# Kernel tuning notes

Measured on AMD Instinct MI355X. Metric: run time of the kernel, lower is better.

The kernel has to match this reference:

```python
"""Four post-norm (DeepNorm) hybrid decoder layers over a full causal sequence.

Per layer (a = DeepNorm alpha):
  x <- LN(a*x + 0.5*FFN_1(x))            first macaron half-step SwiGLU
  x <- LN(a*x + Mix(x))                  parallel head-group token mixing
  x <- LN(a*x + MemAttn(x, mem))         4-head cross-attention into 256 memory tokens
  x <- LN(a*x + 0.5*FFN_2(x))            second macaron half-step SwiGLU
Mix: ONE combined input projection whose columns are split among four head groups
  A  MoBA block-sparse attention, learned top-3 block choice (4 heads x 128)
  B  multi-head latent attention with decoupled rotary key (4 heads, v 128)
  C  native sparse attention: compressed / selected / sliding-window branches, sigmoid gates (4 heads x 128)
  D  DSA: lightweight indexer picks top-k keys per query (4 heads x 128)
Group outputs are concatenated (width 2048) and mapped by ONE output projection.

Inputs: x (BATCH, SEQ, D_MODEL) f32, mem (BATCH, 256, D_MODEL) f32, positions (BATCH, SEQ) int32,
per-layer weights stacked on a leading DEPTH axis. Output: (BATCH, SEQ, D_MODEL).
"""
import jax, jax.numpy as jnp
from jax import lax
import numpy as np

D_MODEL = 2048
BATCH = 1
SEQ = 8192
DEPTH = 4

HEAD_DIM = 128
ROPE_THETA = 10000.0
Q_CHUNK = 128
LN_EPS = 1e-5
RMS_EPS = 1e-6

MOBA_HEADS = 4
MOBA_BLOCK = 256
MOBA_TOPK = 3

MLA_HEADS = 4
MLA_Q_RANK = 512
MLA_KV_RANK = 512
MLA_NOPE = 128
MLA_ROPE = 64
MLA_V = 128

NSA_HEADS = 4
NSA_CMP_STRIDE = 16
NSA_CMP_LEN = 2 * NSA_CMP_STRIDE
NSA_SEL_BLOCK = 64
NSA_SEL_TOPK = 16
NSA_WINDOW = 512
NSA_BRANCH_KV = 6

DSA_HEADS = 4
DSA_IDX_HEADS = 16
DSA_IDX_DIM = 64
DSA_TOPK = 256

MEM_LEN = 256
MEM_HEADS = 4

D_FF = 5632
D_MIX = (MOBA_HEADS + MLA_HEADS + NSA_HEADS + DSA_HEADS) * HEAD_DIM
DN_ALPHA = (2 * DEPTH) ** 0.25
DN_BETA = (8 * DEPTH) ** -0.25

IN_SIZES = (
    MOBA_HEADS * HEAD_DIM, MOBA_HEADS * HEAD_DIM, MOBA_HEADS * HEAD_DIM,
    MLA_Q_RANK, MLA_KV_RANK, MLA_ROPE,
    NSA_HEADS * HEAD_DIM, NSA_BRANCH_KV * HEAD_DIM, 3 * NSA_HEADS,
    DSA_HEADS * HEAD_DIM, DSA_HEADS * HEAD_DIM, DSA_HEADS * HEAD_DIM,
    DSA_IDX_HEADS * DSA_IDX_DIM, DSA_IDX_DIM, DSA_IDX_HEADS,
)
D_IN = sum(IN_SIZES)


def layer_norm(x, g, b):
    xf = x.astype(jnp.float32)
    mu = jnp.mean(xf, -1, keepdims=True)
    var = jnp.mean(jnp.square(xf - mu), -1, keepdims=True)
    return ((xf - mu) * lax.rsqrt(var + LN_EPS) * g + b).astype(x.dtype)


def rms_norm(x, g):
    xf = x.astype(jnp.float32)
    return (xf * lax.rsqrt(jnp.mean(xf * xf, -1, keepdims=True) + RMS_EPS) * g).astype(x.dtype)


def rope(x, pos):
    d = x.shape[-1]
    inv = ROPE_THETA ** (-jnp.arange(0, d, 2, dtype=jnp.float32) / d)
    ang = pos.astype(jnp.float32)[..., None] * inv
    cos, sin = jnp.cos(ang)[:, :, None, :], jnp.sin(ang)[:, :, None, :]
    x1, x2 = jnp.split(x.astype(jnp.float32), 2, axis=-1)
    return jnp.concatenate([x1 * cos - x2 * sin, x1 * sin + x2 * cos], -1).astype(x.dtype)


def masked_softmax(logits, mask):
    lf = jnp.where(mask, logits.astype(jnp.float32), -jnp.inf)
    m = jnp.max(lf, -1, keepdims=True)
    m = jnp.where(jnp.isfinite(m), m, 0.0)
    e = jnp.where(mask, jnp.exp(lf - m), 0.0)
    s = jnp.sum(e, -1, keepdims=True)
    return e / jnp.where(s > 0, s, 1.0)


def to_chunks(t):
    b, s = t.shape[:2]
    return jnp.moveaxis(t.reshape((b, s // Q_CHUNK, Q_CHUNK) + t.shape[2:]), 1, 0)


def from_chunks(t):
    t = jnp.moveaxis(t, 0, 1)
    return t.reshape((t.shape[0], -1) + t.shape[3:])


def swiglu(x, w_gu, w_down):
    g, u = jnp.split(x @ w_gu, 2, axis=-1)
    return (jax.nn.silu(g) * u) @ w_down


def moba_attention(q, k, v, pos):
    """MoBA: each query keeps its own block (causal) + top-3 fully-past blocks scored by q . mean(k_block)."""
    B, S, H, D = q.shape
    q, k = rope(q, pos), rope(k, pos)
    nb = -(-S // MOBA_BLOCK)
    pad = ((0, 0), (0, nb * MOBA_BLOCK - S), (0, 0), (0, 0))
    kb = jnp.pad(k, pad).reshape(B, nb, MOBA_BLOCK, H, D).transpose(0, 3, 1, 2, 4)
    vb = jnp.pad(v, pad).reshape(B, nb, MOBA_BLOCK, H, D).transpose(0, 3, 1, 2, 4)
    k_mean = jnp.mean(kb.astype(jnp.float32), axis=3)
    n_sel = min(MOBA_TOPK, nb - 1)
    scale = D ** -0.5
    b_ix = jnp.arange(B)[:, None, None, None]
    h_ix = jnp.arange(H)[None, :, None, None]

    def block(args):
        qc, c = args
        qc = qc.transpose(0, 2, 1, 3)
        qpos = c * Q_CHUNK + jnp.arange(Q_CHUNK)
        cur = qpos[0] // MOBA_BLOCK
        k_own = lax.dynamic_index_in_dim(kb, cur, axis=2, keepdims=False)
        v_own = lax.dynamic_index_in_dim(vb, cur, axis=2, keepdims=False)
        own_pos = cur * MOBA_BLOCK + jnp.arange(MOBA_BLOCK)
        logits = [jnp.einsum('bhqd,bhkd->bhqk', qc, k_own)]
        masks = [jnp.broadcast_to(own_pos[None, :] <= qpos[:, None], (B, H, Q_CHUNK, MOBA_BLOCK))]
        if n_sel > 0:
            gate = jnp.einsum('bhqd,bhnd->bhqn', qc.astype(jnp.float32), k_mean)
            gate = jnp.where(jnp.arange(nb) < cur, gate, -jnp.inf)
            _, idx = lax.top_k(gate, n_sel)
            k_sel = kb[b_ix, h_ix, idx]
            v_sel = vb[b_ix, h_ix, idx]
            logits.append(jnp.einsum('bhqd,bhqnkd->bhqnk', qc, k_sel).reshape(B, H, Q_CHUNK, n_sel * MOBA_BLOCK))
            sel_ok = jnp.broadcast_to((idx < cur)[..., None], idx.shape + (MOBA_BLOCK,))
            masks.append(sel_ok.reshape(B, H, Q_CHUNK, n_sel * MOBA_BLOCK))
        p = masked_softmax(jnp.concatenate(logits, -1) * scale, jnp.concatenate(masks, -1)).astype(v.dtype)
        out = jnp.einsum('bhqk,bhkd->bqhd', p[..., :MOBA_BLOCK], v_own)
        if n_sel > 0:
            p_sel = p[..., MOBA_BLOCK:].reshape(B, H, Q_CHUNK, n_sel, MOBA_BLOCK)
            out = out + jnp.einsum('bhqnk,bhqnkd->bqhd', p_sel, v_sel)
        return out

    out = lax.map(block, (to_chunks(q), jnp.arange(S // Q_CHUNK)))
    return from_chunks(out).reshape(B, S, H * D)


def mla_attention(c_q, c_kv, k_rope, g_cq, g_ckv, w_uq, w_ukv, pos):
    """Multi-head latent attention: low-rank q / kv latents, decoupled shared rotary key."""
    B, S, _ = c_q.shape
    q = (rms_norm(c_q, g_cq) @ w_uq).reshape(B, S, MLA_HEADS, MLA_NOPE + MLA_ROPE)
    q_nope, q_rope = q[..., :MLA_NOPE], rope(q[..., MLA_NOPE:], pos)
    kv = (rms_norm(c_kv, g_ckv) @ w_ukv).reshape(B, S, MLA_HEADS, MLA_NOPE + MLA_V)
    k_nope, v = kv[..., :MLA_NOPE], kv[..., MLA_NOPE:]
    k_r = rope(k_rope[:, :, None, :], pos)[:, :, 0]
    scale = (MLA_NOPE + MLA_ROPE) ** -0.5
    kpos = jnp.arange(S)

    def block(args):
        qn, qr, c = args
        qpos = c * Q_CHUNK + jnp.arange(Q_CHUNK)
        logits = (jnp.einsum('bqhd,bkhd->bhqk', qn, k_nope) + jnp.einsum('bqhd,bkd->bhqk', qr, k_r)) * scale
        p = masked_softmax(logits, kpos[None, :] <= qpos[:, None]).astype(v.dtype)
        return jnp.einsum('bhqk,bkhd->bqhd', p, v)

    out = lax.map(block, (to_chunks(q_nope), to_chunks(q_rope), jnp.arange(S // Q_CHUNK)))
    return from_chunks(out).reshape(B, S, MLA_HEADS * MLA_V)


def nsa_attention(q, kv, gate_logits, cmp_pe, cmp_w1, cmp_w2, pos):
    """Native sparse attention: gated sum of compressed, selected-block and sliding-window branches."""
    B, S, H, D = q.shape
    k_cmp, v_cmp, k_slc, v_slc, k_win, v_win = (kv[:, :, i] for i in range(NSA_BRANCH_KV))
    scale = D ** -0.5
    t_pos = jnp.arange(S)

    n_cmp = S // NSA_CMP_STRIDE - 1

    def compress(t, i):
        tw = t.reshape(B, S // NSA_CMP_STRIDE, NSA_CMP_STRIDE, D)
        blocks = jnp.concatenate([tw[:, :-1], tw[:, 1:]], axis=2) + cmp_pe[i]
        return jax.nn.gelu(blocks.reshape(B, n_cmp, NSA_CMP_LEN * D) @ cmp_w1[i]) @ cmp_w2[i]

    kc, vc = compress(k_cmp, 0), compress(v_cmp, 1)
    cmp_end = jnp.arange(n_cmp) * NSA_CMP_STRIDE + NSA_CMP_LEN - 1
    p_cmp = masked_softmax(jnp.einsum('bshd,bnd->bhsn', q, kc) * scale, cmp_end[None, :] <= t_pos[:, None])
    o_cmp = jnp.einsum('bhsn,bnd->bshd', p_cmp.astype(vc.dtype), vc)

    ratio = NSA_SEL_BLOCK // NSA_CMP_STRIDE
    lead = NSA_CMP_LEN // NSA_CMP_STRIDE - 1
    n_blk = S // NSA_SEL_BLOCK
    pp = jnp.pad(jnp.sum(p_cmp, axis=1), ((0, 0), (0, 0), (lead, ratio * n_blk - n_cmp)))
    imp = sum(pp[..., r:r + ratio * n_blk:ratio] for r in range(ratio + lead))
    blk = jnp.arange(n_blk)
    cur = (t_pos // NSA_SEL_BLOCK)[:, None]
    forced = (blk == 0) | (blk == cur) | (blk == cur - 1)
    imp = jnp.where(blk > cur, -jnp.inf, jnp.where(forced, jnp.inf, imp))
    k_top = min(NSA_SEL_TOPK, n_blk)
    _, sel_idx = lax.top_k(imp, k_top)
    sel_valid = sel_idx <= cur

    q_r = rope(q, pos)
    k_slc = rope(k_slc[:, :, None], pos)[:, :, 0]
    k_win = rope(k_win[:, :, None], pos)[:, :, 0]
    ksb = k_slc.reshape(B, n_blk, NSA_SEL_BLOCK, D)
    vsb = v_slc.reshape(B, n_blk, NSA_SEL_BLOCK, D)
    kwp = jnp.pad(k_win, ((0, 0), (NSA_WINDOW, 0), (0, 0)))
    vwp = jnp.pad(v_win, ((0, 0), (NSA_WINDOW, 0), (0, 0)))
    b_ix = jnp.arange(B)[:, None, None]

    def block(args):
        qc, idx, valid, c = args
        qpos = c * Q_CHUNK + jnp.arange(Q_CHUNK)
        k_sel = ksb[b_ix, idx].reshape(B, Q_CHUNK, k_top * NSA_SEL_BLOCK, D)
        v_sel = vsb[b_ix, idx].reshape(B, Q_CHUNK, k_top * NSA_SEL_BLOCK, D)
        kpos = (idx[..., None] * NSA_SEL_BLOCK + jnp.arange(NSA_SEL_BLOCK)).reshape(B, Q_CHUNK, -1)
        m_sel = (kpos <= qpos[None, :, None]) & jnp.repeat(valid, NSA_SEL_BLOCK, axis=-1)
        p = masked_softmax(jnp.einsum('bqhd,bqkd->bhqk', qc, k_sel) * scale, m_sel[:, None])
        o_slc = jnp.einsum('bhqk,bqkd->bqhd', p.astype(v_sel.dtype), v_sel)
        start = c * Q_CHUNK
        k_w = lax.dynamic_slice_in_dim(kwp, start, NSA_WINDOW + Q_CHUNK, axis=1)
        v_w = lax.dynamic_slice_in_dim(vwp, start, NSA_WINDOW + Q_CHUNK, axis=1)
        wpos = start - NSA_WINDOW + jnp.arange(NSA_WINDOW + Q_CHUNK)
        diff = qpos[:, None] - wpos[None, :]
        m_win = (wpos[None, :] >= 0) & (diff >= 0) & (diff < NSA_WINDOW)
        p = masked_softmax(jnp.einsum('bqhd,bkd->bhqk', qc, k_w) * scale, m_win)
        o_win = jnp.einsum('bhqk,bkd->bqhd', p.astype(v_w.dtype), v_w)
        return o_slc, o_win

    o_slc, o_win = lax.map(block, (to_chunks(q_r), to_chunks(sel_idx), to_chunks(sel_valid), jnp.arange(S // Q_CHUNK)))
    o_slc, o_win = from_chunks(o_slc), from_chunks(o_win)
    g = jax.nn.sigmoid(gate_logits.astype(jnp.float32)).reshape(B, S, H, 3).astype(q.dtype)
    out = g[..., 0:1] * o_cmp + g[..., 1:2] * o_slc + g[..., 2:3] * o_win
    return out.reshape(B, S, H * D)


def dsa_attention(q, k, v, iq, ik, iw, pos):
    """DSA: indexer I[t,s] = sum_h w[t,h] relu(q_idx[t,h] . k_idx[s]); attend to the top-k admissible keys."""
    B, S, H, D = q.shape
    q, k = rope(q, pos), rope(k, pos)
    iq = rope(iq.reshape(B, S, DSA_IDX_HEADS, DSA_IDX_DIM), pos)
    ik = rope(ik[:, :, None], pos)[:, :, 0]
    keep = min(DSA_TOPK, S // 4)
    scale = D ** -0.5
    b_ix = jnp.arange(B)[:, None, None]
    kpos = jnp.arange(S)

    def block(args):
        qc, iqc, wc, c = args
        qpos = c * Q_CHUNK + jnp.arange(Q_CHUNK)
        dots = jnp.einsum('bqhd,bkd->bqhk', iqc, ik).astype(jnp.float32) * (DSA_IDX_DIM ** -0.5)
        score = jnp.einsum('bqhk,bqh->bqk', jax.nn.relu(dots), wc.astype(jnp.float32) * (DSA_IDX_HEADS ** -0.5))
        score = jnp.where(kpos[None, :] <= qpos[:, None], score, -jnp.inf)
        _, idx = lax.top_k(score, keep)
        valid = idx <= qpos[None, :, None]
        k_sel = k[b_ix, idx]
        v_sel = v[b_ix, idx]
        p = masked_softmax(jnp.einsum('bqhd,bqkhd->bhqk', qc, k_sel) * scale, valid[:, None])
        return jnp.einsum('bhqk,bqkhd->bqhd', p.astype(v_sel.dtype), v_sel)

    out = lax.map(block, (to_chunks(q), to_chunks(iq), to_chunks(iw), jnp.arange(S // Q_CHUNK)))
    return from_chunks(out).reshape(B, S, H * D)


def hybrid_mixer(x, pos, w_in, w_out, g_cq, g_ckv, w_uq, w_ukv, cmp_pe, cmp_w1, cmp_w2):
    B, S, _ = x.shape
    h = x @ w_in
    splits = np.cumsum(IN_SIZES)[:-1].tolist()
    (a_q, a_k, a_v, b_cq, b_ckv, b_kr, c_q, c_kv, c_g,
     d_q, d_k, d_v, d_iq, d_ik, d_iw) = jnp.split(h, splits, axis=-1)
    heads = lambda t, n: t.reshape(B, S, n, -1)
    o_a = moba_attention(heads(a_q, MOBA_HEADS), heads(a_k, MOBA_HEADS), heads(a_v, MOBA_HEADS), pos)
    o_b = mla_attention(b_cq, b_ckv, b_kr, g_cq, g_ckv, w_uq, w_ukv, pos)
    o_c = nsa_attention(heads(c_q, NSA_HEADS), heads(c_kv, NSA_BRANCH_KV), c_g, cmp_pe, cmp_w1, cmp_w2, pos)
    o_d = dsa_attention(heads(d_q, DSA_HEADS), heads(d_k, DSA_HEADS), heads(d_v, DSA_HEADS), d_iq, d_ik, d_iw, pos)
    return jnp.concatenate([o_a, o_b, o_c, o_d], axis=-1) @ w_out


def memory_cross_attention(x, mem, wq, wkv, wo):
    B, S, _ = x.shape
    M = mem.shape[1]
    q = (x @ wq).reshape(B, S, MEM_HEADS, HEAD_DIM)
    k, v = jnp.split((mem @ wkv).reshape(B, M, 2 * MEM_HEADS, HEAD_DIM), 2, axis=2)
    logits = jnp.einsum('bshd,bmhd->bhsm', q, k) * (HEAD_DIM ** -0.5)
    p = jax.nn.softmax(logits.astype(jnp.float32), axis=-1).astype(v.dtype)
    return jnp.einsum('bhsm,bmhd->bshd', p, v).reshape(B, S, MEM_HEADS * HEAD_DIM) @ wo


def setup_inputs(seed: int = 0) -> dict:
    key = jax.random.key(seed)
    ks = jax.random.split(key, 20)

    def w(k, shape, fan_in, scale=1.0):
        return jax.random.normal(k, shape, jnp.float32) * (scale * fan_in ** -0.5)

    hd = HEAD_DIM
    return {
        'x': jax.random.normal(ks[0], (BATCH, SEQ, D_MODEL), jnp.float32),
        'mem': jax.random.normal(ks[1], (BATCH, MEM_LEN, D_MODEL), jnp.float32),
        'positions': jnp.broadcast_to(jnp.arange(SEQ, dtype=jnp.int32), (BATCH, SEQ)),
        'ln_g': 1.0 + 0.02 * jax.random.normal(ks[2], (DEPTH, 4, D_MODEL), jnp.float32),
        'ln_b': 0.02 * jax.random.normal(ks[3], (DEPTH, 4, D_MODEL), jnp.float32),
        'ffn_w_gu': w(ks[4], (DEPTH, 2, D_MODEL, 2 * D_FF), D_MODEL),
        'ffn_w_down': w(ks[5], (DEPTH, 2, D_FF, D_MODEL), D_FF, DN_BETA),
        'w_in': w(ks[6], (DEPTH, D_MODEL, D_IN), D_MODEL),
        'w_out': w(ks[7], (DEPTH, D_MIX, D_MODEL), D_MIX, DN_BETA),
        'mla_g_cq': 1.0 + 0.02 * jax.random.normal(ks[8], (DEPTH, MLA_Q_RANK), jnp.float32),
        'mla_g_ckv': 1.0 + 0.02 * jax.random.normal(ks[9], (DEPTH, MLA_KV_RANK), jnp.float32),
        'mla_w_uq': w(ks[10], (DEPTH, MLA_Q_RANK, MLA_HEADS * (MLA_NOPE + MLA_ROPE)), MLA_Q_RANK),
        'mla_w_ukv': w(ks[11], (DEPTH, MLA_KV_RANK, MLA_HEADS * (MLA_NOPE + MLA_V)), MLA_KV_RANK),
        'nsa_cmp_pe': 0.02 * jax.random.normal(ks[12], (DEPTH, 2, NSA_CMP_LEN, hd), jnp.float32),
        'nsa_cmp_w1': w(ks[13], (DEPTH, 2, NSA_CMP_LEN * hd, hd), NSA_CMP_LEN * hd),
        'nsa_cmp_w2': w(ks[14], (DEPTH, 2, hd, hd), hd),
        'mem_wq': w(ks[15], (DEPTH, D_MODEL, MEM_HEADS * hd), D_MODEL),
        'mem_wkv': w(ks[16], (DEPTH, D_MODEL, 2 * MEM_HEADS * hd), D_MODEL),
        'mem_wo': w(ks[17], (DEPTH, MEM_HEADS * hd, D_MODEL), MEM_HEADS * hd, DN_BETA),
    }


def reference(x, mem, positions, ln_g, ln_b, ffn_w_gu, ffn_w_down, w_in, w_out,
              mla_g_cq, mla_g_ckv, mla_w_uq, mla_w_ukv, nsa_cmp_pe, nsa_cmp_w1, nsa_cmp_w2,
              mem_wq, mem_wkv, mem_wo):
    for l in range(DEPTH):
        x = layer_norm(DN_ALPHA * x + 0.5 * swiglu(x, ffn_w_gu[l, 0], ffn_w_down[l, 0]), ln_g[l, 0], ln_b[l, 0])
        mix = hybrid_mixer(x, positions, w_in[l], w_out[l], mla_g_cq[l], mla_g_ckv[l], mla_w_uq[l], mla_w_ukv[l],
                           nsa_cmp_pe[l], nsa_cmp_w1[l], nsa_cmp_w2[l])
        x = layer_norm(DN_ALPHA * x + mix, ln_g[l, 1], ln_b[l, 1])
        x = layer_norm(DN_ALPHA * x + memory_cross_attention(x, mem, mem_wq[l], mem_wkv[l], mem_wo[l]), ln_g[l, 2], ln_b[l, 2])
        x = layer_norm(DN_ALPHA * x + 0.5 * swiglu(x, ffn_w_gu[l, 1], ffn_w_down[l, 1]), ln_g[l, 3], ln_b[l, 3])
    return x
```

## Files before the change

### kernel.hip

```cpp
#include <hip/hip_runtime.h>
#include <cstdio>
#include <cstdint>

#ifndef USE_FA
#define USE_FA 1
#endif
#ifndef FA_MASK
#define FA_MASK 0x1f
#endif
#ifndef MK_STEP_LAUNCHES
#define MK_STEP_LAUNCHES 0
#endif

#define GAS __attribute__((address_space(1)))
#define LAS __attribute__((address_space(3)))
typedef _Float16 h16;
typedef _Float16 half8 __attribute__((ext_vector_type(8)));
typedef _Float16 half4 __attribute__((ext_vector_type(4)));
typedef _Float16 half2v __attribute__((ext_vector_type(2)));
typedef float f32x4 __attribute__((ext_vector_type(4)));
typedef float f32x2 __attribute__((ext_vector_type(2)));
typedef unsigned u32x4 __attribute__((ext_vector_type(4)));
typedef unsigned long long u64;

constexpr int S = 8192, DM = 2048, DFF = 5632, DEPTH = 4, MEMLEN = 256;
constexpr int D_IN = 6556, NIN = 6656;
constexpr float LN_EPS = 1e-5f, RMS_EPS = 1e-6f;
constexpr float DN_ALPHA = 1.681792830507429f;
constexpr int NWAVES = 8, NTHREADS = 512;

constexpr size_t al256(size_t x) { return (x + 255) & ~(size_t)255; }
constexpr size_t WS_CTL = 0, CTL_BYTES = 1u << 20;
constexpr size_t WS_WGU  = CTL_BYTES;
constexpr size_t WS_WD   = WS_WGU  + (size_t)DEPTH * 2 * 2 * DFF * DM * 2;
constexpr size_t WS_WIN  = WS_WD   + (size_t)DEPTH * 2 * DM * DFF * 2;
constexpr size_t WS_WOUT = WS_WIN  + (size_t)DEPTH * NIN * DM * 2;
constexpr size_t WS_WUQ  = WS_WOUT + (size_t)DEPTH * DM * DM * 2;
constexpr size_t WS_WUKV = WS_WUQ  + (size_t)DEPTH * 768 * 512 * 2;
constexpr size_t WS_WC1  = WS_WUKV + (size_t)DEPTH * 1024 * 512 * 2;
constexpr size_t WS_WMQ  = WS_WC1  + (size_t)DEPTH * 2 * 256 * 2048 * 2;
constexpr size_t WS_WMKV = WS_WMQ  + (size_t)DEPTH * 512 * DM * 2;
constexpr size_t WS_WMO  = WS_WMKV + (size_t)DEPTH * 1024 * DM * 2;
constexpr size_t WS_XF   = WS_WMO  + (size_t)DEPTH * DM * 512 * 2;
constexpr size_t WS_XH   = WS_XF   + (size_t)S * DM * 4;
constexpr size_t WS_Z    = WS_XH   + (size_t)S * DM * 2;
constexpr size_t WS_HB   = WS_Z    + (size_t)S * DM * 4;
constexpr size_t WS_MEMH = WS_HB   + (size_t)S * DFF * 2;
constexpr size_t WS_MK   = WS_MEMH + (size_t)MEMLEN * DM * 2;
constexpr size_t WS_MV   = WS_MK   + (size_t)DEPTH * 4 * MEMLEN * 128 * 2;
constexpr size_t WS_T128C = WS_MV  + (size_t)DEPTH * 4 * MEMLEN * 128 * 2;
constexpr size_t WS_T128S = WS_T128C + (size_t)S * 64 * 4;
constexpr size_t WS_T64C  = WS_T128S + (size_t)S * 64 * 4;
constexpr size_t WS_T64S  = WS_T64C + (size_t)S * 32 * 4;
constexpr size_t HEADBUF = (size_t)S * 128 * 2;
constexpr size_t WS_AQ   = WS_T64S + (size_t)S * 32 * 4;
constexpr size_t WS_AK   = WS_AQ + 4 * HEADBUF;
constexpr size_t WS_AV   = WS_AK + 4 * HEADBUF;
constexpr size_t WS_BCQ  = WS_AV + 4 * HEADBUF;
constexpr size_t WS_BCKV = WS_BCQ + (size_t)S * 512 * 2;
constexpr size_t WS_BKR  = WS_BCKV + (size_t)S * 512 * 2;
constexpr size_t WS_Q192 = WS_BKR + (size_t)S * 64 * 2;
constexpr size_t WS_KN   = WS_Q192 + (size_t)4 * S * 192 * 2;
constexpr size_t WS_BV   = WS_KN + 4 * HEADBUF;
constexpr size_t WS_CQRAW = WS_BV + 4 * HEADBUF;
constexpr size_t WS_CQROPE = WS_CQRAW + 4 * HEADBUF;
constexpr size_t WS_KCMP = WS_CQROPE + 4 * HEADBUF;
constexpr size_t WS_VCMP = WS_KCMP + HEADBUF;
constexpr size_t WS_KSLC = WS_VCMP + HEADBUF;
constexpr size_t WS_VSLC = WS_KSLC + HEADBUF;
constexpr size_t WS_KWIN = WS_VSLC + HEADBUF;
constexpr size_t WS_VWIN = WS_KWIN + HEADBUF;
constexpr size_t WS_SMALL = WS_VWIN + HEADBUF;
constexpr size_t WS_DQ   = WS_SMALL + (size_t)S * 32 * 4;
constexpr size_t WS_DK   = WS_DQ + 4 * HEADBUF;
constexpr size_t WS_DV   = WS_DK + 4 * HEADBUF;
constexpr size_t WS_IQ   = WS_DV + 4 * HEADBUF;
constexpr size_t WS_IK   = WS_IQ + (size_t)S * 1024 * 2;
constexpr size_t WS_SSQQ = WS_IK + (size_t)S * 64 * 2;
constexpr size_t WS_SSQKV = WS_SSQQ + (size_t)S * 8 * 4;
constexpr size_t WS_YK   = WS_SSQKV + (size_t)S * 8 * 4;
constexpr size_t WS_YV   = WS_YK + (size_t)512 * 256 * 4;
constexpr size_t WS_KC   = WS_YV + (size_t)512 * 256 * 4;
constexpr size_t WS_VC   = WS_KC + (size_t)512 * 128 * 4;
constexpr size_t WS_CBIAS = WS_VC + (size_t)512 * 128 * 4;
constexpr size_t WS_KMEAN = WS_CBIAS + (size_t)DEPTH * 2 * 128 * 4;
constexpr size_t WS_MOBASEL = WS_KMEAN + (size_t)4 * 32 * 128 * 4;
constexpr size_t WS_OCMP = WS_MOBASEL + (size_t)S * 16 * 4;
constexpr size_t WS_NSASEL = WS_OCMP + (size_t)S * 512 * 4;
constexpr size_t WS_NSAMASK = WS_NSASEL + (size_t)S * 16 * 4;
constexpr size_t WS_DSALIST = WS_NSAMASK + (size_t)S * 4 * 4;
constexpr size_t WS_DSAMASK = WS_DSALIST + (size_t)S * 256 * 4;
constexpr size_t WS_OMIX = WS_DSAMASK + (size_t)S * 128 * 8;
constexpr size_t WS_MQ   = WS_OMIX + (size_t)S * DM * 2;
constexpr size_t WS_MO   = WS_MQ + 4 * HEADBUF;
constexpr size_t WS_KC16 = WS_MO + (size_t)S * 512 * 2;
constexpr size_t WS_VC16 = WS_KC16 + (size_t)512 * 128 * 2;
constexpr size_t WS_LNG = WS_VC16 + (size_t)512 * 128 * 2;
constexpr size_t WS_LNB = WS_LNG + (size_t)16 * DM * 4;
constexpr size_t WS_W2C = WS_LNB + (size_t)16 * DM * 4;
constexpr size_t WS_SCORES = al256(WS_W2C + (size_t)8 * 128 * 128 * 4);
constexpr size_t WS_END  = WS_SCORES + (size_t)S * S * 4;

constexpr int CW_TMO = 0, CW_CODE = 1, CW_BAR = 4096;

constexpr int RING_BYTES = 131072;
constexpr int LDSCTL_OFF = RING_BYTES, MISC_OFF = LDSCTL_OFF + 320;
constexpr int LDS_BYTES = 147456;

#define RLX_AGENT __ATOMIC_RELAXED, __HIP_MEMORY_SCOPE_AGENT
#define LDS_WAIT() asm volatile("s_waitcnt lgkmcnt(0)" ::: "memory")
#define VM_WAIT() asm volatile("s_waitcnt vmcnt(0)" ::: "memory")

__device__ const double ROPE_INV[64] = {
1.0, 0.8659643233600653, 0.7498942093324559, 0.6493816315762113,
0.5623413251903491, 0.4869675251658631, 0.4216965034285822, 0.3651741272548377,
0.31622776601683794, 0.27384196342643613, 0.23713737056616552, 0.2053525026457146,
0.1778279410038923, 0.1539926526059492, 0.1333521432163324, 0.11547819846894582,
0.1, 0.08659643233600653, 0.07498942093324558, 0.06493816315762113,
0.05623413251903491, 0.04869675251658631, 0.042169650342858224, 0.03651741272548377,
0.03162277660168379, 0.027384196342643614, 0.023713737056616554, 0.02053525026457146,
0.01778279410038923, 0.01539926526059492, 0.01333521432163324, 0.011547819846894581,
0.01, 0.008659643233600654, 0.007498942093324558, 0.006493816315762113,
0.005623413251903491, 0.004869675251658631, 0.004216965034285823, 0.003651741272548377,
0.0031622776601683794, 0.0027384196342643613, 0.0023713737056616554, 0.002053525026457146,
0.0017782794100389228, 0.001539926526059492, 0.001333521432163324, 0.0011547819846894581,
0.001, 0.0008659643233600654, 0.0007498942093324559, 0.0006493816315762113,
0.0005623413251903491, 0.0004869675251658631, 0.00042169650342858224, 0.0003651741272548377,
0.00031622776601683794, 0.0002738419634264361, 0.00023713737056616554, 0.0002053525026457146,
0.00017782794100389227, 0.0001539926526059492, 0.0001333521432163324, 0.00011547819846894582
};
namespace pg8 {
constexpr int BM = 256, BK = 64, HALF = 128, HTB = HALF * BK * 2, STAGE_BYTES = 8 * HTB, NXCD = 8, WGM = 8;
__host__ __device__ __forceinline__ int lds_byte(int r, int c) { const int st = (r >> 4) * 2 + (c >> 5), rr = r & 15, cc = c & 31, ob = rr * 64 + cc * 2; return st * 1024 + (ob ^ (((ob >> 9) & 1) << 5)); }
__host__ __device__ __forceinline__ void stage_rc(int b, int& R, int& C) { const int st = b / 1024, sb = b % 1024, swz = sb ^ (((sb >> 9) & 1) << 5); R = (st >> 1) * 16 + swz / 64; C = (st & 1) * 32 + (swz % 64) / 2; }
__host__ __device__ __forceinline__ int perm32(int rho) { const int n = rho >> 4, i = rho & 15; return 8 * (i >> 2) + 4 * n + (i & 3); }
struct Unit { int pm, pn; };
struct Gemm { const h16* A; const h16* Bt; int M, N, K; };
struct StaticOrder {
    int nM, nN, nwg, G, c;
    __host__ __device__ void init(int M, int N, int G_, int c_) { nM = M / BM; nN = N / BM; nwg = nM * nN; G = G_; c = c_; }
    __host__ __device__ bool next(int i, Unit& u) const {
        const long L = (long)i * G + c; if (L >= nwg) return false;
        int wgid = (int)L; { const int q = nwg / NXCD, r = nwg % NXCD, xcd = wgid % NXCD, off = wgid / NXCD; wgid = (xcd < r ? xcd * (q + 1) : r * (q + 1) + (xcd - r) * q) + off; }
        const int nig = WGM * nN, gid = wgid / nig, fm = gid * WGM, gsz = (nM - fm) < WGM ? (nM - fm) : WGM;
        u.pm = fm + ((wgid % nig) % gsz); u.pn = (wgid % nig) / gsz; return true;
    }
    __device__ __forceinline__ void a_ready(const Unit&) const {}
    __device__ __forceinline__ void done(const Unit&) const {}
};
template <class Epi, class Sched, bool ALIGN_EPI = false, bool SP2 = false>
__device__ __forceinline__ void gemm_phase(LAS unsigned char* lds, const Gemm g, const Sched& S, const Epi& E) {
    int tid_ = threadIdx.x; asm volatile("" : "+v"(tid_));
    const int tid = tid_, wid = __builtin_amdgcn_readfirstlane(tid >> 6), lane = tid & 63, wr = wid >> 2, wc = wid & 3, fr = lane & 15, fq = lane >> 4;
    const int K = g.K, nt = K / BK;
    unsigned voffA[2], voffB[2];
#pragma unroll
    for (int i = 0; i < 2; ++i) { int R, C; stage_rc(tid * 16 + i * 8192, R, C); const int Rb = Epi::PERM ? ((R & ~31) + perm32(R & 31)) : R;
        voffA[i] = (unsigned)(R * K + C) * 2u; voffB[i] = (unsigned)(Rb * K + C) * 2u; }
    const size_t kstep = (size_t)(BK * 2);
    const size_t hstep = (size_t)HALF * K * 2;
    const size_t tstep = 2 * hstep;
    const unsigned ldsw = (unsigned)wid * 1024u;
    const int aoff = lds_byte(wr * 64 + fr, fq * 8), boff = lds_byte(wc * 32 + fr, fq * 8);
#define PG8_SA(b, h) (((b) * 2 + (h)) * HTB)
#define PG8_SB(b, h) ((4 + (b) * 2 + (h)) * HTB)
#define PG8_STAGE(bufoff, gbase, voff) do { _Pragma("unroll") for (int _i = 0; _i < 2; ++_i) \
        __builtin_amdgcn_global_load_lds((const unsigned*)((const char*)(gbase) + (voff)[_i]), (LAS unsigned*)(lds + (bufoff) + ldsw + _i * 8192), 16, 0, 0); } while (0)
#define PG8_LDA(dst, b, h) do { _Pragma("unroll") for (int m = 0; m < 4; ++m) _Pragma("unroll") for (int k = 0; k < 2; ++k) dst[m][k] = *(const LAS half8*)(lds + PG8_SA(b, h) + aoff + m * 2048 + k * 1024); } while (0)
#define PG8_LDB(dst, b, h) do { _Pragma("unroll") for (int n = 0; n < 2; ++n) _Pragma("unroll") for (int k = 0; k < 2; ++k) dst[n][k] = *(const LAS half8*)(lds + PG8_SB(b, h) + boff + n * 2048 + k * 1024); } while (0)
#define PG8_MMA(ai, bj, At, Bt) do { __builtin_amdgcn_s_setprio(1); _Pragma("unroll") for (int m = 0; m < 4; ++m) _Pragma("unroll") for (int n = 0; n < 2; ++n) _Pragma("unroll") for (int k = 0; k < 2; ++k) \
        acc[ai][bj][m][n] = __builtin_amdgcn_mfma_f32_16x16x32_f16(Bt[n][k], At[m][k], acc[ai][bj][m][n], 0, 0, 0); __builtin_amdgcn_s_setprio(0); } while (0)
#define PG8_WAIT_V(n) asm volatile("s_waitcnt vmcnt(" #n ")" ::: "memory")
#define PG8_WAIT_L(n) asm volatile("s_waitcnt lgkmcnt(" #n ")" ::: "memory")
#define PG8_BAR __builtin_amdgcn_s_barrier()
#define PG8_SCHED __builtin_amdgcn_sched_barrier(0)
    Unit cur, nxt; int ui = 0;
    if (!S.next(0, cur)) return;
    f32x4 acc[2][2][4][2];
#pragma unroll
    for (int a = 0; a < 2; ++a)
#pragma unroll
        for (int b = 0; b < 2; ++b)
#pragma unroll
            for (int m = 0; m < 4; ++m)
#pragma unroll
                for (int n = 0; n < 2; ++n) acc[a][b][m][n] = (f32x4){0.f, 0.f, 0.f, 0.f};
    half8 At[4][2], B0[2][2], B1[2][2];
    const char* cA = (const char*)g.A + (size_t)cur.pm * tstep; const char* cB = (const char*)g.Bt + (size_t)cur.pn * tstep;
    S.a_ready(cur);
    if constexpr (SP2) {
        PG8_STAGE(PG8_SB(0, 0), cB, voffB); PG8_STAGE(PG8_SB(0, 1), cB + hstep, voffB); PG8_STAGE(PG8_SA(0, 0), cA, voffA); PG8_STAGE(PG8_SA(0, 1), cA + hstep, voffA);
        if (wr == 1) PG8_BAR;
        PG8_WAIT_V(2); PG8_BAR;
        PG8_STAGE(PG8_SB(1, 0), cB + kstep, voffB); PG8_STAGE(PG8_SA(1, 0), cA + kstep, voffA); PG8_STAGE(PG8_SB(1, 1), cB + hstep + kstep, voffB);
        PG8_WAIT_V(6); PG8_BAR;
    } else {
        PG8_STAGE(PG8_SB(0, 0), cB, voffB); PG8_STAGE(PG8_SA(0, 0), cA, voffA); PG8_STAGE(PG8_SB(0, 1), cB + hstep, voffB); PG8_STAGE(PG8_SA(0, 1), cA + hstep, voffA);
        if (wr == 1) PG8_BAR;
        PG8_WAIT_V(4); PG8_BAR;
        PG8_STAGE(PG8_SB(1, 0), cB + kstep, voffB); PG8_STAGE(PG8_SA(1, 0), cA + kstep, voffA); PG8_STAGE(PG8_SB(1, 1), cB + hstep + kstep, voffB);
        PG8_WAIT_V(6); PG8_BAR;
    }
    for (;;) {
        const bool has_next = S.next(ui + 1, nxt);
        const char* nA = has_next ? (const char*)g.A + (size_t)nxt.pm * tstep : cA; const char* nB = has_next ? (const char*)g.Bt + (size_t)nxt.pn * tstep : cB;
        for (int t = 0; t < nt; t += 2) {
            const bool last = (t == nt - 2);
            const char* a1 = cA + (size_t)(t + 1) * kstep;
            const char* a2 = last ? nA : cA + (size_t)(t + 2) * kstep; const char* b2 = last ? nB : cB + (size_t)(t + 2) * kstep;
            const char* a3 = a2 + kstep; const char* b3 = b2 + kstep;
            if (last && has_next) S.a_ready(nxt);
            if constexpr (SP2) {
            PG8_LDB(B0, 0, 0); PG8_LDB(B1, 0, 1); PG8_SCHED; PG8_LDA(At, 0, 0); PG8_STAGE(PG8_SA(1, 1), a1 + hstep, voffA);
            PG8_WAIT_V(8); PG8_WAIT_L(0); PG8_BAR; PG8_MMA(0, 0, At, B0); PG8_MMA(0, 1, At, B1); PG8_BAR; PG8_SCHED;
            PG8_LDA(At, 0, 1); PG8_STAGE(PG8_SB(0, 0), b2, voffB); PG8_STAGE(PG8_SB(0, 1), b2 + hstep, voffB); PG8_STAGE(PG8_SA(0, 0), a2, voffA);
            PG8_WAIT_V(8); PG8_WAIT_L(0); PG8_BAR; PG8_MMA(1, 0, At, B0); PG8_MMA(1, 1, At, B1); PG8_BAR; PG8_SCHED;
            PG8_LDB(B0, 1, 0); PG8_LDB(B1, 1, 1); PG8_SCHED; PG8_LDA(At, 1, 0); PG8_STAGE(PG8_SA(0, 1), a2 + hstep, voffA);
            PG8_WAIT_V(8); PG8_WAIT_L(0); PG8_BAR; PG8_MMA(0, 0, At, B0); PG8_MMA(0, 1, At, B1); PG8_BAR; PG8_SCHED;
            PG8_LDA(At, 1, 1); PG8_STAGE(PG8_SB(1, 0), b3, voffB); PG8_STAGE(PG8_SB(1, 1), b3 + hstep, voffB); PG8_STAGE(PG8_SA(1, 0), a3, voffA);
            PG8_WAIT_V(8); PG8_WAIT_L(0); PG8_BAR; PG8_MMA(1, 0, At, B0); PG8_MMA(1, 1, At, B1); PG8_BAR; PG8_SCHED;
            } else {
            PG8_LDB(B0, 0, 0); PG8_SCHED; PG8_LDA(At, 0, 0); PG8_STAGE(PG8_SA(1, 1), a1 + hstep, voffA);
            PG8_WAIT_L(8); PG8_BAR; PG8_WAIT_L(0); PG8_MMA(0, 0, At, B0); PG8_BAR; PG8_SCHED;
            PG8_LDB(B1, 0, 1); PG8_STAGE(PG8_SB(0, 0), b2, voffB);
            PG8_BAR; PG8_WAIT_L(0); PG8_MMA(0, 1, At, B1); PG8_BAR;
            PG8_LDA(At, 0, 1); PG8_STAGE(PG8_SA(0, 0), a2, voffA);
            PG8_BAR; PG8_WAIT_L(0); PG8_MMA(1, 0, At, B0); PG8_BAR; PG8_SCHED;
            PG8_STAGE(PG8_SB(0, 1), b2 + hstep, voffB);
            PG8_WAIT_V(6); PG8_BAR; PG8_MMA(1, 1, At, B1); PG8_BAR;
            PG8_LDB(B0, 1, 0); PG8_SCHED; PG8_LDA(At, 1, 0); PG8_STAGE(PG8_SA(0, 1), a2 + hstep, voffA);
            PG8_WAIT_L(8); PG8_BAR; PG8_WAIT_L(0); PG8_MMA(0, 0, At, B0); PG8_BAR; PG8_SCHED;
            PG8_LDB(B1, 1, 1); PG8_STAGE(PG8_SB(1, 0), b3, voffB);
            PG8_BAR; PG8_WAIT_L(0); PG8_MMA(0, 1, At, B1); PG8_BAR;
            PG8_LDA(At, 1, 1); PG8_STAGE(PG8_SA(1, 0), a3, voffA);
            PG8_BAR; PG8_WAIT_L(0); PG8_MMA(1, 0, At, B0); PG8_BAR; PG8_SCHED;
            PG8_STAGE(PG8_SB(1, 1), b3 + hstep, voffB);
            PG8_WAIT_V(6); PG8_BAR; PG8_MMA(1, 1, At, B1); PG8_BAR;
            }
        }
        if constexpr (ALIGN_EPI) { if (wr == 0) PG8_BAR; }
        if constexpr (!Epi::AFTER_DRAIN) { E(acc, cur, wr, wc, fr, fq); S.done(cur); }
        if (!has_next) break;
#pragma unroll
        for (int a = 0; a < 2; ++a)
#pragma unroll
            for (int b = 0; b < 2; ++b)
#pragma unroll
                for (int m = 0; m < 4; ++m)
#pragma unroll
                    for (int n = 0; n < 2; ++n) acc[a][b][m][n] = (f32x4){0.f, 0.f, 0.f, 0.f};
        cur = nxt; cA = nA; cB = nB; ++ui;
        if constexpr (ALIGN_EPI) { if (wr == 1) PG8_BAR; }
    }
    PG8_WAIT_V(0);
    if constexpr (!ALIGN_EPI) { if (wr == 0) PG8_BAR; }
    PG8_BAR;
    if constexpr (Epi::AFTER_DRAIN) { E.fused(acc, cur, wr, wc, fr, fq, lds, wid, lane); S.done(cur); }
#undef PG8_SA
#undef PG8_SB
#undef PG8_STAGE
#undef PG8_LDA
#undef PG8_LDB
#undef PG8_MMA
#undef PG8_WAIT_V
#undef PG8_WAIT_L
#undef PG8_BAR
#undef PG8_SCHED
}
}
#define XB_TMO      128
#define XB_XCNT(j)  (256  + 64 * (j))
#define XB_XSUB(j)  (1280 + 64 * (j))
#define XB_XGEN(j)  (2304 + 64 * (j))
#define XB_TOP      3328
#define XB_TOPGEN   3392
#define XCD_BAR_WORDS 3456
#define XB_SPIN_CAP (1u << 18)

__device__ __forceinline__ unsigned xb_ld(unsigned* p)              { return __hip_atomic_load(p, __ATOMIC_RELAXED, __HIP_MEMORY_SCOPE_AGENT); }
__device__ __forceinline__ unsigned xb_add(unsigned* p, unsigned v) { return __hip_atomic_fetch_add(p, v, __ATOMIC_RELAXED, __HIP_MEMORY_SCOPE_AGENT); }
__device__ __forceinline__ unsigned xb_xcc_id() { return (unsigned)__builtin_amdgcn_s_getreg((3 << 11) | 20) & 0xFu; }
#define XB_SPIN(cond, bar) do { unsigned _sp = 0; while (cond) { __builtin_amdgcn_s_sleep(1); \
    if ((++_sp & 255u) == 0u) { if (xb_ld(&(bar)[XB_TMO])) break; if (_sp > XB_SPIN_CAP) { atomicAdd(&(bar)[XB_TMO], 1u); break; } } } } while (0)

struct XcdBarrier {
    unsigned* bar; unsigned x;
    volatile LAS unsigned* st;
};

__device__ __forceinline__ XcdBarrier xcd_barrier_post(unsigned* bar, volatile LAS unsigned* st) {
    XcdBarrier b; b.bar = bar; b.x = xb_xcc_id(); b.st = st;
    if (threadIdx.x == 0) (void)xb_add(&bar[XB_XCNT(b.x)], 1u);
    return b;
}
__device__ __forceinline__ void xcd_barrier_complete(unsigned* bar, unsigned x, unsigned& nloc, unsigned& nx) {
    const unsigned G = gridDim.x * gridDim.y * gridDim.z;
    unsigned sum, cnt, mine, sp = 0u;
    for (;;) {
        sum = 0u; cnt = 0u; mine = 0u;
#pragma unroll
        for (unsigned j = 0; j < 16; ++j) { const unsigned c = xb_ld(&bar[XB_XCNT(j)]); sum += c; cnt += (c > 0u) ? 1u : 0u; mine = (j == x) ? c : mine; }
        if (sum == G) break;
        __builtin_amdgcn_s_sleep(1);
        if ((++sp & 255u) == 0u) { if (xb_ld(&bar[XB_TMO])) break; if (sp > XB_SPIN_CAP) { atomicAdd(&bar[XB_TMO], 1u); break; } }
    }
    nloc = mine > 0u ? mine : 1u; nx = cnt > 0u ? cnt : 1u;
}

__device__ __forceinline__ void xcd_barrier(const XcdBarrier& b) {
    asm volatile("s_waitcnt vmcnt(0)" ::: "memory");
    __syncthreads();
    if (threadIdx.x == 0) {
        unsigned* bar = b.bar;
        __builtin_amdgcn_s_waitcnt(0);
        unsigned nloc = b.st[0], nx = b.st[1];
        if (nloc == 0u) { xcd_barrier_complete(bar, b.x, nloc, nx); b.st[0] = nloc; b.st[1] = nx; }
        const unsigned old = xb_add(&bar[XB_XSUB(b.x)], 1u);
        const unsigned gen = old / nloc;
        if (old + 1u == (gen + 1u) * nloc) {
            __builtin_amdgcn_fence(__ATOMIC_RELEASE, "agent");
            asm volatile("s_waitcnt vmcnt(0)" ::: "memory");
            const unsigned og = xb_add(&bar[XB_TOP], 1u);
            const unsigned tg = og / nx;
            if (og + 1u == (tg + 1u) * nx) xb_add(&bar[XB_TOPGEN], 1u);
            else XB_SPIN(xb_ld(&bar[XB_TOPGEN]) == tg, bar);
            __builtin_amdgcn_fence(__ATOMIC_ACQUIRE, "agent");
            xb_add(&bar[XB_XGEN(b.x)], 1u);
            asm volatile("s_waitcnt vmcnt(0)" ::: "memory");
        } else {
            XB_SPIN(xb_ld(&bar[XB_XGEN(b.x)]) == gen, bar);
            __builtin_amdgcn_fence(__ATOMIC_ACQUIRE, "agent");
            asm volatile("s_waitcnt vmcnt(0)" ::: "memory");
        }
    }
    __syncthreads();
}
struct Frame {
    LAS unsigned char* lds;
    volatile LAS unsigned* MISC;
    unsigned* ctl;
    unsigned char* ws;
    int tid, lane, wave;
    int G;
    const float* in[19];
    float* out;
};
enum { IN_X = 0, IN_MEM, IN_POS, IN_LNG, IN_LNB, IN_WGU, IN_WD, IN_WIN, IN_WOUT, IN_GCQ, IN_GCKV, IN_WUQ, IN_WUKV, IN_PE, IN_W1, IN_W2, IN_MWQ, IN_MWKV, IN_MWO };

__device__ __forceinline__ float wave_sum(float v) {
#pragma unroll
    for (int o = 1; o < 64; o <<= 1) v += __shfl_xor(v, o);
    return v;
}
__device__ __forceinline__ float wave_max(float v) {
#pragma unroll
    for (int o = 1; o < 64; o <<= 1) v = fmaxf(v, __shfl_xor(v, o));
    return v;
}
__device__ __forceinline__ half8 pack_h8(f32x4 a, f32x4 b) {
    half8 r; r[0] = (h16)a[0]; r[1] = (h16)a[1]; r[2] = (h16)a[2]; r[3] = (h16)a[3]; r[4] = (h16)b[0]; r[5] = (h16)b[1]; r[6] = (h16)b[2]; r[7] = (h16)b[3]; return r;
}

struct EpiSwiglu {
    static constexpr bool PERM = true, AFTER_DRAIN = false;
    h16* H;
    __device__ __forceinline__ void operator()(const f32x4 (&acc)[2][2][4][2], const pg8::Unit& u, int wr, int wc, int fr, int fq) const {
        const int row0 = u.pm * 256 + wr * 64 + fr, col0 = u.pn * 128 + wc * 32 + 8 * fq;
#pragma unroll
        for (int ai = 0; ai < 2; ++ai)
#pragma unroll
            for (int m = 0; m < 4; ++m) {
                f32x4 o[2];
#pragma unroll
                for (int n = 0; n < 2; ++n)
#pragma unroll
                    for (int j = 0; j < 4; ++j) { const float g = acc[ai][0][m][n][j], uu = acc[ai][1][m][n][j]; o[n][j] = g * __builtin_amdgcn_rcpf(1.0f + __expf(-g)) * uu; }
                *(half8*)(H + (size_t)(row0 + ai * 128 + m * 16) * DFF + col0) = pack_h8(o[0], o[1]);
            }
    }
};
struct EpiResid {
    static constexpr bool PERM = false, AFTER_DRAIN = false;
    const float* xf; float* z; float s;
    __device__ __forceinline__ void operator()(const f32x4 (&acc)[2][2][4][2], const pg8::Unit& u, int wr, int wc, int fr, int fq) const {
        const int row0 = u.pm * 256 + wr * 64 + fr, col0 = u.pn * 256 + wc * 32 + 4 * fq;
#pragma unroll
        for (int ai = 0; ai < 2; ++ai)
#pragma unroll
            for (int m = 0; m < 4; ++m) { const size_t off = (size_t)(row0 + ai * 128 + m * 16) * DM + col0;
#pragma unroll
                for (int bj = 0; bj < 2; ++bj)
#pragma unroll
                    for (int n = 0; n < 2; ++n) { const f32x4 xv = *(const f32x4*)(xf + off + bj * 128 + n * 16); *(f32x4*)(z + off + bj * 128 + n * 16) = xv * DN_ALPHA + acc[ai][bj][m][n] * s; } }
    }
};

enum { JOB_WIN = 0, JOB_UQ, JOB_UKV, JOB_Y, JOB_MQ, JOB_MKV };
struct WaveDst { h16* p0; h16* p1; int ld; int colA, colB; int rope; h16* raw; float* f32p; float* ssq; int ssq_part; bool none; };
template <int JOB> __device__ __forceinline__ WaveDst proj_dst(unsigned char* ws, int t, int wc, int fq, int aux) {
    WaveDst d; d.p0 = nullptr; d.p1 = nullptr; d.ld = 128; d.rope = 0; d.raw = nullptr; d.f32p = nullptr; d.ssq = nullptr; d.ssq_part = 0; d.none = false;
    const int cp = wc * 32 + 8 * fq;
    d.colA = cp & 63; d.colB = cp & 63;
    const int hs = wc >> 1;
    if constexpr (JOB == JOB_WIN) {
        if (t < 11) {
            d.rope = 1; d.colB = d.colA + 64;
            size_t base;
            if (t < 2) base = WS_AQ + (size_t)(2 * t + hs) * HEADBUF;
            else if (t < 4) base = WS_AK + (size_t)(2 * (t - 2) + hs) * HEADBUF;
            else if (t < 6) { base = WS_CQROPE + (size_t)(2 * (t - 4) + hs) * HEADBUF; d.raw = (h16*)(ws + WS_CQRAW + (size_t)(2 * (t - 4) + hs) * HEADBUF); }
            else if (t == 6) base = hs ? WS_KWIN : WS_KSLC;
            else if (t < 9) base = WS_DQ + (size_t)(2 * (t - 7) + hs) * HEADBUF;
            else base = WS_DK + (size_t)(2 * (t - 9) + hs) * HEADBUF;
            d.p0 = d.p1 = (h16*)(ws + base);
        } else if (t < 15) {
            d.rope = 2; d.colA = cp & 31; d.colB = d.colA + 32; d.ld = 1024;
            d.p0 = d.p1 = (h16*)(ws + WS_IQ) + (4 * (t - 11) + wc) * 64;
        } else if (t == 15) {
            d.colA = cp & 31; d.colB = d.colA + 32; d.ld = 64;
            if (wc == 0) { d.rope = 2; d.p0 = d.p1 = (h16*)(ws + WS_BKR); }
            else if (wc == 1) { d.rope = 2; d.p0 = d.p1 = (h16*)(ws + WS_IK); }
            else if (wc == 2) { d.f32p = (float*)(ws + WS_SMALL); d.ld = 32; }
            else d.none = true;
        } else {
            if (t < 18) { const int h0 = 2 * (t - 16); d.p0 = (h16*)(ws + WS_AV + (size_t)h0 * HEADBUF) + 64 * hs; d.p1 = (h16*)(ws + WS_AV + (size_t)(h0 + 1) * HEADBUF) + 64 * hs; }
            else if (t < 20) { d.ld = 512; d.p0 = (h16*)(ws + WS_BCQ) + 256 * (t - 18) + 64 * hs; d.p1 = d.p0 + 128; d.ssq = (float*)(ws + WS_SSQQ); d.ssq_part = (t - 18) * 4 + wc; }
            else if (t < 22) { d.ld = 512; d.p0 = (h16*)(ws + WS_BCKV) + 256 * (t - 20) + 64 * hs; d.p1 = d.p0 + 128; d.ssq = (float*)(ws + WS_SSQKV); d.ssq_part = (t - 20) * 4 + wc; }
            else if (t == 22) { d.p0 = (h16*)(ws + WS_KCMP) + 64 * hs; d.p1 = (h16*)(ws + WS_VCMP) + 64 * hs; }
            else if (t == 23) { d.p0 = (h16*)(ws + WS_VSLC) + 64 * hs; d.p1 = (h16*)(ws + WS_VWIN) + 64 * hs; }
            else { const int h0 = 2 * (t - 24); d.p0 = (h16*)(ws + WS_DV + (size_t)h0 * HEADBUF) + 64 * hs; d.p1 = (h16*)(ws + WS_DV + (size_t)(h0 + 1) * HEADBUF) + 64 * hs; }
        }
    } else if constexpr (JOB == JOB_UQ) {
        d.ld = 192;
        if (t < 2) { d.p0 = (h16*)(ws + WS_Q192) + (size_t)(2 * t) * S * 192 + 64 * hs; d.p1 = (h16*)(ws + WS_Q192) + (size_t)(2 * t + 1) * S * 192 + 64 * hs; }
        else { d.rope = 2; d.colA = cp & 31; d.colB = d.colA + 32; d.p0 = d.p1 = (h16*)(ws + WS_Q192) + (size_t)wc * S * 192 + 128; }
        d.ssq = (float*)(ws + WS_SSQQ);
    } else if constexpr (JOB == JOB_UKV) {
        d.p0 = (h16*)(ws + WS_KN + (size_t)t * HEADBUF) + 64 * hs; d.p1 = (h16*)(ws + WS_BV + (size_t)t * HEADBUF) + 64 * hs;
        d.ssq = (float*)(ws + WS_SSQKV);
    } else if constexpr (JOB == JOB_Y) {
        d.f32p = (float*)(ws + (aux ? WS_YV : WS_YK)); d.ld = 256;
    } else if constexpr (JOB == JOB_MQ) {
        d.p0 = (h16*)(ws + WS_MQ + (size_t)(2 * t) * HEADBUF) + 64 * hs; d.p1 = (h16*)(ws + WS_MQ + (size_t)(2 * t + 1) * HEADBUF) + 64 * hs;
    } else {
        const int layer = t >> 2, tt = t & 3, h0 = 2 * (tt & 1);
        const size_t kb = (tt >> 1) ? WS_MV : WS_MK;
        d.p0 = (h16*)(ws + kb) + (size_t)((layer * 4 + h0) * MEMLEN) * 128 + 64 * hs; d.p1 = (h16*)(ws + kb) + (size_t)((layer * 4 + h0 + 1) * MEMLEN) * 128 + 64 * hs;
    }
    return d;
}
template <int JOB> struct EpiProj {
    static constexpr bool PERM = true, AFTER_DRAIN = false;
    unsigned char* ws; int aux;
    __device__ __forceinline__ void operator()(const f32x4 (&acc)[2][2][4][2], const pg8::Unit& u, int wr, int wc, int fr, int fq) const {
        const WaveDst d = proj_dst<JOB>(ws, u.pn, wc, fq, aux);
        if (d.none) return;
        const int row0 = u.pm * 256 + wr * 64 + fr;
        const float* tc = (const float*)(ws + (d.rope == 1 ? WS_T128C : WS_T64C)); const float* ts = (const float*)(ws + (d.rope == 1 ? WS_T128S : WS_T64S));
        const int tw = d.rope == 1 ? 64 : 32;
#pragma unroll
        for (int ai = 0; ai < 2; ++ai)
#pragma unroll
            for (int m = 0; m < 4; ++m) {
                const int row = row0 + ai * 128 + m * 16;
                f32x4 a0 = acc[ai][0][m][0], a1 = acc[ai][0][m][1], b0 = acc[ai][1][m][0], b1 = acc[ai][1][m][1];
                if constexpr (JOB == JOB_UQ || JOB == JOB_UKV) {
                    const f32x4 s0 = *(const f32x4*)(d.ssq + (size_t)row * 8), s1 = *(const f32x4*)(d.ssq + (size_t)row * 8 + 4);
                    const float ss = ((s0[0] + s0[1]) + (s0[2] + s0[3])) + ((s1[0] + s1[1]) + (s1[2] + s1[3]));
                    const float rs = 1.0f / sqrtf(ss * (1.0f / 512.0f) + RMS_EPS);
                    a0 = a0 * rs; a1 = a1 * rs; b0 = b0 * rs; b1 = b1 * rs;
                }
                if constexpr (JOB == JOB_WIN) {
                    if (d.ssq) {
                        float q = 0.f;
#pragma unroll
                        for (int j = 0; j < 4; ++j) q += a0[j] * a0[j] + a1[j] * a1[j] + b0[j] * b0[j] + b1[j] * b1[j];
                        q += __shfl_xor(q, 16); q += __shfl_xor(q, 32);
                        if (fq == 0) d.ssq[(size_t)row * 8 + d.ssq_part] = q;
                    }
                    if (d.raw) { *(half8*)(d.raw + (size_t)row * 128 + d.colA) = pack_h8(a0, a1); *(half8*)(d.raw + (size_t)row * 128 + d.colB) = pack_h8(b0, b1); }
                }
                if (d.f32p) {
                    if constexpr (JOB == JOB_Y) { float* p = d.f32p + (size_t)row * 256 + wc * 32 + 8 * fq; *(f32x4*)p = a0; *(f32x4*)(p + 4) = a1; *(f32x4*)(p + 128) = b0; *(f32x4*)(p + 132) = b1; }
                    else { float* p = d.f32p + (size_t)row * 32 + d.colA; *(f32x4*)p = a0; *(f32x4*)(p + 4) = a1; }
                    continue;
                }
                if (d.rope) {
                    const size_t ti = (size_t)row * tw + d.colA;
                    const f32x4 c0 = *(const f32x4*)(tc + ti), c1 = *(const f32x4*)(tc + ti + 4), s0 = *(const f32x4*)(ts + ti), s1 = *(const f32x4*)(ts + ti + 4);
                    const f32x4 o0 = a0 * c0 - b0 * s0, o1 = a1 * c1 - b1 * s1, q0 = a0 * s0 + b0 * c0, q1 = a1 * s1 + b1 * c1;
                    a0 = o0; a1 = o1; b0 = q0; b1 = q1;
                }
                *(half8*)(d.p0 + (size_t)row * d.ld + d.colA) = pack_h8(a0, a1);
                *(half8*)(d.p1 + (size_t)row * d.ld + d.colB) = pack_h8(b0, b1);
            }
    }
};
__device__ __forceinline__ int win_map(int np) {
    const int t = np >> 8, c = np & 255;
    if (t < 11) {
        const int slot = (c >> 6) & 1, d = (c & 63) + 64 * (c >> 7);
        int base;
        if (t < 2) base = 0 + 256 * t + 128 * slot;
        else if (t < 4) base = 512 + 256 * (t - 2) + 128 * slot;
        else if (t < 6) base = 2624 + 256 * (t - 4) + 128 * slot;
        else if (t == 6) base = slot ? 3648 : 3392;
        else if (t < 9) base = 3916 + 256 * (t - 7) + 128 * slot;
        else base = 4428 + 256 * (t - 9) + 128 * slot;
        return base + d;
    }
    if (t < 15) { const int head = (c >> 5) & 3, d = (c & 31) + 32 * (c >> 7); return 5452 + 64 * (4 * (t - 11) + head) + d; }
    if (t == 15) {
        const int head = (c >> 5) & 3, half = c >> 7, d = (c & 31) + 32 * half;
        if (head == 0) return 2560 + d;
        if (head == 1) return 6476 + d;
        if (head == 2) { if (half) return -1; if (d < 12) return 3904 + d; if (d < 28) return 6540 + (d - 12); return -1; }
        return -1;
    }
    if (t < 18) return 1024 + 256 * (t - 16) + c;
    if (t < 20) return 1536 + 256 * (t - 18) + c;
    if (t < 22) return 2048 + 256 * (t - 20) + c;
    if (t == 22) return 3136 + c;
    if (t == 23) return c < 128 ? 3520 + c : 3776 + (c - 128);
    return 4940 + 256 * (t - 24) + c;
}
__device__ __forceinline__ int uq_map(int np) {
    const int t = np >> 8, c = np & 255;
    if (t < 2) { const int slot = c >> 6, head = 2 * t + (slot >> 1), d = 64 * (slot & 1) + (c & 63); return head * 192 + d; }
    const int head = (c >> 5) & 3, d = (c & 31) + 32 * (c >> 7); return head * 192 + 128 + d;
}
enum { WK_GU0 = 0, WK_GU1, WK_D0, WK_D1, WK_IN, WK_OUT, WK_UQ, WK_UKV, WK_C1K, WK_C1V, WK_MQ, WK_MKV, WK_MO, WK_N };
struct WJob { const float* W; h16* dst; int K, NP, kind; const float* kscale; };
__device__ __forceinline__ long wsrc(int kind, int k, int np) {
    switch (kind) {
        case WK_GU0: case WK_GU1: { const int pn = np >> 8, c = np & 255; const int col = c < 128 ? 128 * pn + c : DFF + 128 * pn + (c - 128); return (long)k * (2 * DFF) + col; }
        case WK_D0: case WK_D1: return (long)k * DM + np;
        case WK_IN: { const int col = win_map(np); return col < 0 ? -1 : (long)k * D_IN + col; }
        case WK_OUT: return (long)k * DM + np;
        case WK_UQ: return (long)k * 768 + uq_map(np);
        case WK_UKV: return (long)k * 1024 + np;
        case WK_C1K: case WK_C1V: return (long)((np >> 7) * 2048 + k) * 128 + (np & 127);
        case WK_MQ: return (long)k * 512 + np;
        case WK_MKV: return (long)k * 1024 + np;
        default: return (long)k * DM + np;
    }
}
__device__ __forceinline__ void p0_transpose_item(const WJob& J, LAS float* scr, int item, int lane) {
    const int nblk = J.NP / 32, kb = item / nblk, nb = item % nblk, k0 = 64 * kb, n0 = 32 * nb;
#pragma unroll 8
    for (int i = 0; i < 32; ++i) { const int kk = 2 * i + (lane >> 5); const long so = wsrc(J.kind, k0 + kk, n0 + (lane & 31));
        float v = so >= 0 ? J.W[so] : 0.f; if (J.kscale) v *= J.kscale[k0 + kk]; scr[kk * 33 + (lane & 31)] = v; }
    LDS_WAIT(); asm volatile("" ::: "memory");
    const int c = lane & 7;
#pragma unroll
    for (int j = 0; j < 4; ++j) { const int n = (lane >> 3) + 8 * j; const LAS float* s = scr + (8 * c) * 33 + n;
        half8 o; o[0] = (h16)s[0]; o[1] = (h16)s[33]; o[2] = (h16)s[66]; o[3] = (h16)s[99]; o[4] = (h16)s[132]; o[5] = (h16)s[165]; o[6] = (h16)s[198]; o[7] = (h16)s[231];
        *(half8*)(J.dst + (size_t)(n0 + n) * J.K + k0 + 8 * c) = o; }
    LDS_WAIT(); asm volatile("" ::: "memory");
}
constexpr int WK_ITEMS[WK_N] = { 2 * DFF * DM / 2048, 2 * DFF * DM / 2048, DM * DFF / 2048, DM * DFF / 2048, NIN * DM / 2048, DM * DM / 2048, 768 * 512 / 2048, 1024 * 512 / 2048,
                                 256 * 2048 / 2048, 256 * 2048 / 2048, 512 * DM / 2048, 1024 * DM / 2048, DM * 512 / 2048 };
constexpr int wk_items_per_layer() { int s = 0; for (int i = 0; i < WK_N; ++i) s += WK_ITEMS[i]; return s; }
constexpr int IPL = wk_items_per_layer();
__device__ __forceinline__ WJob wjob(Frame& F, int l, int kind) {
    WJob J; J.kind = kind; J.kscale = nullptr;
    unsigned char* ws = F.ws;
    switch (kind) {
        case WK_GU0: case WK_GU1: { const int f = kind - WK_GU0; J.W = F.in[IN_WGU] + (size_t)(l * 2 + f) * DM * 2 * DFF; J.dst = (h16*)(ws + WS_WGU) + (size_t)(l * 2 + f) * 2 * DFF * DM; J.K = DM; J.NP = 2 * DFF; break; }
        case WK_D0: case WK_D1: { const int f = kind - WK_D0; J.W = F.in[IN_WD] + (size_t)(l * 2 + f) * DFF * DM; J.dst = (h16*)(ws + WS_WD) + (size_t)(l * 2 + f) * DM * DFF; J.K = DFF; J.NP = DM; break; }
        case WK_IN: J.W = F.in[IN_WIN] + (size_t)l * DM * D_IN; J.dst = (h16*)(ws + WS_WIN) + (size_t)l * NIN * DM; J.K = DM; J.NP = NIN; break;
        case WK_OUT: J.W = F.in[IN_WOUT] + (size_t)l * DM * DM; J.dst = (h16*)(ws + WS_WOUT) + (size_t)l * DM * DM; J.K = DM; J.NP = DM; break;
        case WK_UQ: J.W = F.in[IN_WUQ] + (size_t)l * 512 * 768; J.dst = (h16*)(ws + WS_WUQ) + (size_t)l * 768 * 512; J.K = 512; J.NP = 768; J.kscale = F.in[IN_GCQ] + l * 512; break;
        case WK_UKV: J.W = F.in[IN_WUKV] + (size_t)l * 512 * 1024; J.dst = (h16*)(ws + WS_WUKV) + (size_t)l * 1024 * 512; J.K = 512; J.NP = 1024; J.kscale = F.in[IN_GCKV] + l * 512; break;
        case WK_C1K: case WK_C1V: { const int i = kind - WK_C1K; J.W = F.in[IN_W1] + (size_t)(l * 2 + i) * 4096 * 128; J.dst = (h16*)(ws + WS_WC1) + (size_t)(l * 2 + i) * 256 * 2048; J.K = 2048; J.NP = 256; break; }
        case WK_MQ: J.W = F.in[IN_MWQ] + (size_t)l * DM * 512; J.dst = (h16*)(ws + WS_WMQ) + (size_t)l * 512 * DM; J.K = DM; J.NP = 512; break;
        case WK_MKV: J.W = F.in[IN_MWKV] + (size_t)l * DM * 1024; J.dst = (h16*)(ws + WS_WMKV) + (size_t)l * 1024 * DM; J.K = DM; J.NP = 1024; break;
        default: J.W = F.in[IN_MWO] + (size_t)l * 512 * DM; J.dst = (h16*)(ws + WS_WMO) + (size_t)l * DM * 512; J.K = 512; J.NP = DM; break;
    }
    return J;
}
__device__ __forceinline__ void sincos_d(double a, float& sn, float& cs) {
    const double k = __builtin_rint(a * 0.63661977236758134308);
    double r = __builtin_fma(-k, 1.57079632679489655800e+00, a); r = __builtin_fma(-k, 6.12323399573676603587e-17, r);
    const double r2 = r * r;
    double s = -1.0 / 1307674368000.0; s = s * r2 + 1.0 / 6227020800.0; s = s * r2 - 1.0 / 39916800.0; s = s * r2 + 1.0 / 362880.0; s = s * r2 - 1.0 / 5040.0; s = s * r2 + 1.0 / 120.0; s = s * r2 - 1.0 / 6.0; s = s * r2 * r + r;
    double c = 1.0 / 20922789888000.0; c = c * r2 - 1.0 / 87178291200.0; c = c * r2 + 1.0 / 479001600.0; c = c * r2 - 1.0 / 3628800.0; c = c * r2 + 1.0 / 40320.0; c = c * r2 - 1.0 / 720.0; c = c * r2 + 1.0 / 24.0; c = c * r2 - 0.5; c = c * r2 + 1.0;
    const int q = ((int)k) & 3;
    const double ss = (q == 0) ? s : (q == 1) ? c : (q == 2) ? -s : -c;
    const double cc = (q == 0) ? c : (q == 1) ? -s : (q == 2) ? -c : s;
    sn = (float)ss; cs = (float)cc;
}
__device__ __forceinline__ void p0_prologue(Frame& F) { int lane = F.lane; asm volatile("" : "+v"(lane));
    LAS float* scr = (LAS float*)(F.lds + F.wave * 16384);
    const int gw = blockIdx.x * NWAVES + F.wave, NGW = F.G * NWAVES;
    for (int it = gw; it < DEPTH * IPL; it += NGW) {
        const int l = it / IPL; int r = it % IPL; int kind = 0;
#pragma unroll
        for (int k = 0; k < WK_N; ++k) { if (kind == k && r >= WK_ITEMS[k]) { r -= WK_ITEMS[k]; kind = k + 1; } }
        const WJob J = wjob(F, l, kind);
        p0_transpose_item(J, scr, r, lane);
    }
    const int* pos = (const int*)F.in[IN_POS];
    for (int m = gw; m < S; m += NGW) {
        const f32x4* xr = (const f32x4*)(F.in[IN_X] + (size_t)m * DM) + lane;
        f32x4* xo = (f32x4*)((float*)(F.ws + WS_XF) + (size_t)m * DM) + lane;
        half4* xh = (half4*)((h16*)(F.ws + WS_XH) + (size_t)m * DM) + lane;
#pragma unroll
        for (int j = 0; j < 8; ++j) { const f32x4 v = xr[64 * j]; xo[64 * j] = v; half4 h; h[0] = (h16)v[0]; h[1] = (h16)v[1]; h[2] = (h16)v[2]; h[3] = (h16)v[3]; xh[64 * j] = h; }
        const double p = (double)pos[m];
        float sn, cs; sincos_d(p * ROPE_INV[lane], sn, cs);
        ((float*)(F.ws + WS_T128C))[(size_t)m * 64 + lane] = cs; ((float*)(F.ws + WS_T128S))[(size_t)m * 64 + lane] = sn;
        if ((lane & 1) == 0) { ((float*)(F.ws + WS_T64C))[(size_t)m * 32 + (lane >> 1)] = cs; ((float*)(F.ws + WS_T64S))[(size_t)m * 32 + (lane >> 1)] = sn; }
    }
    for (int m = gw; m < MEMLEN; m += NGW) {
        const f32x4* xr = (const f32x4*)(F.in[IN_MEM] + (size_t)m * DM) + lane;
        half4* xh = (half4*)((h16*)(F.ws + WS_MEMH) + (size_t)m * DM) + lane;
#pragma unroll
        for (int j = 0; j < 8; ++j) { const f32x4 v = xr[64 * j]; half4 h; h[0] = (h16)v[0]; h[1] = (h16)v[1]; h[2] = (h16)v[2]; h[3] = (h16)v[3]; xh[64 * j] = h; }
    }
    for (int i = gw * 64 + lane; i < 16 * DM; i += NGW * 64) { ((float*)(F.ws + WS_LNG))[i] = F.in[IN_LNG][i]; ((float*)(F.ws + WS_LNB))[i] = F.in[IN_LNB][i]; }
    for (int i = gw * 64 + lane; i < 8 * 128 * 128; i += NGW * 64) ((float*)(F.ws + WS_W2C))[i] = F.in[IN_W2][i];
    for (int it = gw; it < DEPTH * 2 * 8; it += NGW) {
        const int li = it >> 3, n = (it & 7) * 16 + (lane & 15), kq = lane >> 4;
        const float* pe = F.in[IN_PE] + (size_t)li * 4096; const float* w1 = F.in[IN_W1] + (size_t)li * 4096 * 128;
        float a = 0.f;
        for (int k = kq; k < 4096; k += 4) a += pe[k] * w1[(size_t)k * 128 + n];
        a += __shfl_xor(a, 16); a += __shfl_xor(a, 32);
        if (kq == 0) ((float*)(F.ws + WS_CBIAS))[li * 128 + n] = a;
    }
}
__device__ __forceinline__ void ln_phase(Frame& F, const float* z, const float* g, const float* b, float* of, h16* oh) { int lane = F.lane; asm volatile("" : "+v"(lane));
    const int gw = blockIdx.x * NWAVES + F.wave, NGW = F.G * NWAVES;
    f32x4 gv[8], bv[8];
#pragma unroll
    for (int j = 0; j < 8; ++j) { gv[j] = ((const f32x4*)g)[lane + 64 * j]; bv[j] = ((const f32x4*)b)[lane + 64 * j]; }
    for (int m = gw; m < S; m += NGW) {
        const f32x4* zr = (const f32x4*)(z + (size_t)m * DM) + lane;
        f32x4 v[8]; float s = 0.f;
#pragma unroll
        for (int j = 0; j < 8; ++j) { v[j] = zr[64 * j]; s += (v[j][0] + v[j][1]) + (v[j][2] + v[j][3]); }
        const float mean = wave_sum(s) * (1.f / DM); float s2 = 0.f;
#pragma unroll
        for (int j = 0; j < 8; ++j) { v[j] = v[j] - mean; s2 += (v[j][0] * v[j][0] + v[j][1] * v[j][1]) + (v[j][2] * v[j][2] + v[j][3] * v[j][3]); }
        const float rstd = 1.f / sqrtf(wave_sum(s2) * (1.f / DM) + LN_EPS);
        f32x4* orow = (f32x4*)(of + (size_t)m * DM) + lane; half4* hrow = (half4*)(oh + (size_t)m * DM) + lane;
#pragma unroll
        for (int j = 0; j < 8; ++j) { const f32x4 o = v[j] * rstd * gv[j] + bv[j]; orow[64 * j] = o; half4 h; h[0] = (h16)o[0]; h[1] = (h16)o[1]; h[2] = (h16)o[2]; h[3] = (h16)o[3]; hrow[64 * j] = h; }
    }
}
struct AttnAcc { float m, l, o0, o1; };
__device__ __forceinline__ void attn_init(AttnAcc& a) { a.m = -1e30f; a.l = 0.f; a.o0 = 0.f; a.o1 = 0.f; }
__device__ __forceinline__ float dot_h(const LAS float* qs, const h16* krow, int n16) {
    float acc = 0.f;
#pragma unroll 4
    for (int j = 0; j < n16; ++j) { const half8 w = *(const half8*)(krow + 8 * j); const f32x4 qa = *(const LAS f32x4*)(qs + 8 * j), qb = *(const LAS f32x4*)(qs + 8 * j + 4);
        acc += (float)w[0] * qa[0] + (float)w[1] * qa[1] + (float)w[2] * qa[2] + (float)w[3] * qa[3] + (float)w[4] * qb[0] + (float)w[5] * qb[1] + (float)w[6] * qb[2] + (float)w[7] * qb[3]; }
    return acc;
}
__device__ __forceinline__ void attn_chunk(AttnAcc& a, int key, float logit, const h16* V, int ldv, int lane) {
    const bool valid = key >= 0;
    const float lg = valid ? logit : -__builtin_inff();
    const float cmax = wave_max(lg);
    if (cmax == -__builtin_inff()) return;
    const float mn = fmaxf(a.m, cmax), alpha = __expf(a.m - mn);
    const float p = valid ? __expf(lg - mn) : 0.f;
    a.l = a.l * alpha + wave_sum(p); a.o0 *= alpha; a.o1 *= alpha; a.m = mn;
    u64 mask = __ballot(valid);
    while (mask) { const int j = __builtin_ctzll(mask); mask &= mask - 1;
        const float pj = __builtin_bit_cast(float, __builtin_amdgcn_readlane(__builtin_bit_cast(int, p), j)); const int kj = __builtin_amdgcn_readlane(key, j);
        const half2v v = *(const half2v*)(V + (size_t)kj * ldv + 2 * lane);
        a.o0 += pj * (float)v[0]; a.o1 += pj * (float)v[1]; }
}
__device__ __forceinline__ void load_q(LAS float* qs, const h16* q, int nd, int lane) {
    for (int i = lane; i < nd / 2; i += 64) { const half2v v = *(const half2v*)(q + 2 * i); qs[2 * i] = (float)v[0]; qs[2 * i + 1] = (float)v[1]; }
    LDS_WAIT(); asm volatile("" ::: "memory");
}
__device__ __forceinline__ void store_o(h16* dst, const AttnAcc& a, int lane) {
    const float inv = a.l > 0.f ? 1.0f / a.l : 0.f; half2v o; o[0] = (h16)(a.o0 * inv); o[1] = (h16)(a.o1 * inv); *(half2v*)(dst + 2 * lane) = o;
}
#define WAVE_ITEMS(it, total) for (int it = blockIdx.x * NWAVES + F.wave; it < (total); it += F.G * NWAVES)
constexpr float SC128 = 0.08838834764831845f, SC192 = 0.07216878364870323f;

__device__ __forceinline__ void moba_kmean_phase(Frame& F) { int lane = F.lane; asm volatile("" : "+v"(lane));
    WAVE_ITEMS(it, 4 * 32) { const int h = it >> 5, n = it & 31; const h16* k = (const h16*)(F.ws + WS_AK + (size_t)h * HEADBUF) + (size_t)n * 256 * 128 + 2 * lane;
        float s0 = 0.f, s1 = 0.f;
        for (int r = 0; r < 256; ++r) { const half2v v = *(const half2v*)(k + (size_t)r * 128); s0 += (float)v[0]; s1 += (float)v[1]; }
        float* o = (float*)(F.ws + WS_KMEAN) + (size_t)it * 128 + 2 * lane; o[0] = s0 * (1.f / 256.f); o[1] = s1 * (1.f / 256.f); }
}
__device__ __forceinline__ float gelu_tanh(float x) { const float u = 0.7978845608028654f * (x + 0.044715f * x * x * x); return 0.5f * x * (1.0f + tanhf(u)); }
__device__ __forceinline__ void nsa_cmp2_phase(Frame& F, int l) { int lane = F.lane; asm volatile("" : "+v"(lane));
    LAS float* hs = (LAS float*)(F.lds + F.wave * 16384);
    WAVE_ITEMS(it, 2 * 511) { const int br = it / 511, i = it % 511;
        const float* Y = (const float*)(F.ws + (br ? WS_YV : WS_YK)); const float* cb = (const float*)(F.ws + WS_CBIAS) + (l * 2 + br) * 128;
        const float* w2 = (const float*)(F.ws + WS_W2C) + (size_t)(l * 2 + br) * 128 * 128;
#pragma unroll
        for (int e = 0; e < 2; ++e) { const int n = lane + 64 * e; hs[n] = gelu_tanh(Y[(size_t)i * 256 + n] + Y[(size_t)(i + 1) * 256 + 128 + n] + cb[n]); }
        LDS_WAIT(); asm volatile("" ::: "memory");
        float o0 = 0.f, o1 = 0.f;
        for (int k = 0; k < 128; ++k) { const float hv = hs[k]; o0 += hv * w2[k * 128 + lane]; o1 += hv * w2[k * 128 + 64 + lane]; }
        float* o = (float*)(F.ws + (br ? WS_VC : WS_KC)) + (size_t)i * 128; o[lane] = o0; o[64 + lane] = o1;
        h16* o16 = (h16*)(F.ws + (br ? WS_VC16 : WS_KC16)) + (size_t)i * 128; o16[lane] = (h16)o0; o16[64 + lane] = (h16)o1;
        if (i == 510) { o16[128 + lane] = (h16)0.f; o16[192 + lane] = (h16)0.f; }
        LDS_WAIT(); asm volatile("" ::: "memory"); }
}
__device__ __forceinline__ void moba_gate_phase(Frame& F) { int lane = F.lane; asm volatile("" : "+v"(lane));
    WAVE_ITEMS(it, S * 4) { const int t = it >> 2, h = it & 3, cur = t >> 8;
        int* sel = (int*)(F.ws + WS_MOBASEL) + (size_t)t * 16 + h * 4;
        const int n = lane & 31; float g = -__builtin_inff();
        if (n < cur) { const h16* q = (const h16*)(F.ws + WS_AQ + (size_t)h * HEADBUF) + (size_t)t * 128; const float* km = (const float*)(F.ws + WS_KMEAN) + (size_t)(h * 32 + n) * 128;
            float a = 0.f;
            for (int d = 0; d < 128; d += 8) { const half8 qv = *(const half8*)(q + d); const f32x4 k0 = *(const f32x4*)(km + d), k1 = *(const f32x4*)(km + d + 4);
                a += (float)qv[0] * k0[0] + (float)qv[1] * k0[1] + (float)qv[2] * k0[2] + (float)qv[3] * k0[3] + (float)qv[4] * k1[0] + (float)qv[5] * k1[1] + (float)qv[6] * k1[2] + (float)qv[7] * k1[3]; }
            g = a; }
        if (lane >= 32) g = -__builtin_inff();
#pragma unroll
        for (int r = 0; r < 3; ++r) { const float mx = wave_max(g); int idx = -1;
            if (mx > -__builtin_inff()) { const u64 bm = __ballot(g == mx); idx = __builtin_ctzll(bm); if (lane == idx) g = -__builtin_inff(); }
            if (lane == 0) sel[r] = idx; }
    }
}
__device__ __forceinline__ void dsa_score_phase(Frame& F) { int lane = F.lane; asm volatile("" : "+v"(lane));
    LAS float* qs = (LAS float*)(F.lds + F.wave * 16384);
    WAVE_ITEMS(t, S) {
        const h16* iq = (const h16*)(F.ws + WS_IQ) + (size_t)t * 1024;
#pragma unroll
        for (int e = 0; e < 2; ++e) { const half8 v = *(const half8*)(iq + (lane + 64 * e) * 8);
#pragma unroll
            for (int j = 0; j < 8; ++j) qs[(lane + 64 * e) * 8 + j] = (float)v[j]; }
        if (lane < 16) qs[1024 + lane] = ((const float*)(F.ws + WS_SMALL))[(size_t)t * 32 + 12 + lane] * (0.25f * 0.125f);
        LDS_WAIT(); asm volatile("" ::: "memory");
        float* sc = (float*)(F.ws + WS_SCORES) + (size_t)t * S;
        for (int c = 0; c * 64 <= t; ++c) { const int s = c * 64 + lane; const h16* ik = (const h16*)(F.ws + WS_IK) + (size_t)s * 64;
            float kv[64];
#pragma unroll
            for (int j = 0; j < 8; ++j) { const half8 v = *(const half8*)(ik + 8 * j);
#pragma unroll
                for (int e = 0; e < 8; ++e) kv[8 * j + e] = (float)v[e]; }
            float score = 0.f;
#pragma unroll 1
            for (int h = 0; h < 16; ++h) { float a = 0.f; const LAS float* qh = qs + h * 64;
#pragma unroll
                for (int d = 0; d < 64; d += 4) { const f32x4 q4 = *(const LAS f32x4*)(qh + d); a += q4[0] * kv[d] + q4[1] * kv[d + 1] + q4[2] * kv[d + 2] + q4[3] * kv[d + 3]; }
                score += qs[1024 + h] * fmaxf(a, 0.f); }
            sc[s] = score; }
        LDS_WAIT(); asm volatile("" ::: "memory");
    }
}
__device__ __forceinline__ void nsa_cmp_select_phase(Frame& F) { int lane = F.lane; asm volatile("" : "+v"(lane));
    LAS float* qs = (LAS float*)(F.lds + F.wave * 16384);
    LAS float* pp = qs + 256;
    const float* kc = (const float*)(F.ws + WS_KC); const float* vc = (const float*)(F.ws + WS_VC);
    WAVE_ITEMS(t, S) {
        const int nvis = t >= 31 ? ((t - 31) >> 4) + 1 : 0;
        float P[8];
#pragma unroll
        for (int c = 0; c < 8; ++c) P[c] = 0.f;
        for (int h = 0; h < 4; ++h) {
            load_q(qs, (const h16*)(F.ws + WS_CQRAW + (size_t)h * HEADBUF) + (size_t)t * 128, 128, lane);
            float lg[8]; float mx = -__builtin_inff();
#pragma unroll
            for (int c = 0; c < 8; ++c) { const int n = c * 64 + lane; lg[c] = -__builtin_inff();
                if (c * 64 < nvis) { const bool ok = n < nvis; const float* kr = kc + (size_t)(ok ? n : 0) * 128; float a = 0.f;
#pragma unroll 4
                    for (int d = 0; d < 128; d += 4) { const f32x4 k4 = *(const f32x4*)(kr + d); const f32x4 q4 = *(const LAS f32x4*)(qs + d); a += k4[0] * q4[0] + k4[1] * q4[1] + k4[2] * q4[2] + k4[3] * q4[3]; }
                    if (ok) lg[c] = a * SC128; }
                mx = fmaxf(mx, lg[c]); }
            mx = wave_max(mx);
            float o0 = 0.f, o1 = 0.f;
            if (nvis > 0) {
                float p[8]; float sum = 0.f;
#pragma unroll
                for (int c = 0; c < 8; ++c) { p[c] = lg[c] > -__builtin_inff() ? __expf(lg[c] - mx) : 0.f; sum += p[c]; }
                sum = wave_sum(sum); const float inv = 1.0f / sum;
#pragma unroll
                for (int c = 0; c < 8; ++c) { p[c] *= inv; P[c] += p[c];
                    if (c * 64 < nvis) { const int lim = min(64, nvis - c * 64);
                        for (int j = 0; j < lim; ++j) { const float pj = __builtin_bit_cast(float, __builtin_amdgcn_readlane(__builtin_bit_cast(int, p[c]), j)); const float* vr = vc + (size_t)(c * 64 + j) * 128;
                            o0 += pj * vr[lane]; o1 += pj * vr[64 + lane]; } } }
            }
            float* oc = (float*)(F.ws + WS_OCMP) + ((size_t)t * 4 + h) * 128; oc[lane] = o0; oc[64 + lane] = o1;
            LDS_WAIT(); asm volatile("" ::: "memory");
        }
#pragma unroll
        for (int c = 0; c < 8; ++c) { const int n = c * 64 + lane; if (n < 511) pp[n + 1] = P[c]; }
        if (lane == 0) { pp[0] = 0.f; pp[512] = 0.f; }
        LDS_WAIT(); asm volatile("" ::: "memory");
        const int cur = t >> 6;
        float v0, v1;
        { const int b = lane; float im = 0.f;
#pragma unroll
          for (int r = 0; r < 5; ++r) im += pp[4 * b + r];
          v0 = (b > cur) ? -__builtin_inff() : ((b == 0 || b == cur || b == cur - 1) ? __builtin_inff() : im); }
        { const int b = lane + 64; float im = 0.f;
#pragma unroll
          for (int r = 0; r < 5; ++r) im += pp[4 * b + r];
          v1 = (b > cur) ? -__builtin_inff() : ((b == cur || b == cur - 1) ? __builtin_inff() : im); }
        int* sel = (int*)(F.ws + WS_NSASEL) + (size_t)t * 16; unsigned m0 = 0, m1 = 0, m2 = 0, m3 = 0;
        for (int r = 0; r < 16; ++r) { const float mx = wave_max(fmaxf(v0, v1)); int idx = -1;
            if (mx > -__builtin_inff()) { const u64 b0 = __ballot(v0 == mx), b1 = __ballot(v1 == mx);
                idx = b0 ? __builtin_ctzll(b0) : 64 + __builtin_ctzll(b1);
                if (idx < 64) { if (lane == idx) v0 = -__builtin_inff(); } else { if (lane == idx - 64) v1 = -__builtin_inff(); }
                if (idx < 32) m0 |= 1u << idx; else if (idx < 64) m1 |= 1u << (idx - 32); else if (idx < 96) m2 |= 1u << (idx - 64); else m3 |= 1u << (idx - 96); }
            if (lane == 0) sel[r] = idx; }
        if (lane == 0) { unsigned* mk = (unsigned*)(F.ws + WS_NSAMASK) + (size_t)t * 4; mk[0] = m0; mk[1] = m1; mk[2] = m2; mk[3] = m3; }
        LDS_WAIT(); asm volatile("" ::: "memory");
    }
}
__device__ __forceinline__ unsigned f2key(float f) { const unsigned u = __builtin_bit_cast(unsigned, f); return (u & 0x80000000u) ? ~u : (u | 0x80000000u); }
__device__ __forceinline__ int wave_sum_i(int v) {
#pragma unroll
    for (int o = 1; o < 64; o <<= 1) v += __shfl_xor(v, o);
    return v;
}
__device__ __forceinline__ void dsa_topk_phase(Frame& F) { int lane = F.lane; asm volatile("" : "+v"(lane));
    WAVE_ITEMS(t, S) {
        asm volatile("" : "+v"(lane));
        const float* sc = (const float*)(F.ws + WS_SCORES) + (size_t)t * S + lane;
        int* list = (int*)(F.ws + WS_DSALIST) + (size_t)t * 256; u64* bm = (u64*)(F.ws + WS_DSAMASK) + (size_t)t * 128;
        unsigned u[128];
#pragma unroll
        for (int c = 0; c < 128; ++c) { u[c] = 0u; if (c * 64 <= t) { const bool ok = lane <= t - c * 64; const float v = ok ? sc[c * 64] : 0.f; u[c] = ok ? f2key(v) : 0u; } }
        unsigned T = 0u; int need_eq = 0;
        if (t >= 256) {
            for (int b = 31; b >= 0; --b) { const unsigned cand = T | (1u << b); int cnt = 0;
#pragma unroll
                for (int c = 0; c < 128; ++c) cnt += (u[c] >= cand) ? 1 : 0;
                cnt = wave_sum_i(cnt);
                if (cnt >= 256) T = cand; }
            int gt = 0;
#pragma unroll
            for (int c = 0; c < 128; ++c) gt += (u[c] > T) ? 1 : 0;
            need_eq = 256 - wave_sum_i(gt);
        } else T = 1u;
        int base = 0;
#pragma unroll
        for (int c = 0; c < 128; ++c) {
            bool selv = u[c] > T;
            if (need_eq > 0) { const u64 eq = __ballot(u[c] == T);
                if (eq) { const int rank = __builtin_popcountll(eq & ((1ull << lane) - 1ull)); selv = selv || (u[c] == T && rank < need_eq); need_eq -= min(need_eq, (int)__builtin_popcountll(eq)); } }
            const u64 sm = __ballot(selv);
            if (lane == 0) bm[c] = sm;
            if (selv) list[base + __builtin_popcountll(sm & ((1ull << lane) - 1ull))] = c * 64 + lane;
            base += __builtin_popcountll(sm);
            __builtin_amdgcn_sched_barrier(0);
        }
        for (int i = base + lane; i < 256; i += 64) list[i] = -1;
    }
}
__device__ __forceinline__ void moba_attn_phase(Frame& F) { int lane = F.lane; asm volatile("" : "+v"(lane));
    LAS float* qs = (LAS float*)(F.lds + F.wave * 16384);
    WAVE_ITEMS(it, S * 4) { const int t = it >> 2, h = it & 3, cur = t >> 8;
        const h16* K = (const h16*)(F.ws + WS_AK + (size_t)h * HEADBUF); const h16* V = (const h16*)(F.ws + WS_AV + (size_t)h * HEADBUF);
        load_q(qs, (const h16*)(F.ws + WS_AQ + (size_t)h * HEADBUF) + (size_t)t * 128, 128, lane);
        const int* sel = (const int*)(F.ws + WS_MOBASEL) + (size_t)t * 16 + h * 4;
        AttnAcc a; attn_init(a);
        for (int bi = 0; bi < 4; ++bi) { const int blk = bi == 0 ? cur : sel[bi - 1]; if (blk < 0) continue;
            for (int c = 0; c < 4; ++c) { const int s = blk * 256 + c * 64 + lane; const int key = (s <= t) ? s : -1;
                if (blk * 256 + c * 64 > t) break;
                const float lg = dot_h(qs, K + (size_t)(key < 0 ? 0 : key) * 128, 16) * SC128;
                attn_chunk(a, key, lg, V, 128, lane); } }
        store_o((h16*)(F.ws + WS_OMIX) + (size_t)t * DM + h * 128, a, lane);
        LDS_WAIT(); asm volatile("" ::: "memory"); }
}
__device__ __forceinline__ void mla_attn_phase(Frame& F) { int lane = F.lane; asm volatile("" : "+v"(lane));
    LAS float* qs = (LAS float*)(F.lds + F.wave * 16384);
    WAVE_ITEMS(it, S * 4) { const int t = it >> 2, h = it & 3;
        const h16* K = (const h16*)(F.ws + WS_KN + (size_t)h * HEADBUF); const h16* KR = (const h16*)(F.ws + WS_BKR); const h16* V = (const h16*)(F.ws + WS_BV + (size_t)h * HEADBUF);
        load_q(qs, (const h16*)(F.ws + WS_Q192) + ((size_t)h * S + t) * 192, 192, lane);
        AttnAcc a; attn_init(a);
        for (int c = 0; c * 64 <= t; ++c) { const int s = c * 64 + lane; const int key = (s <= t) ? s : -1; const int ks = key < 0 ? 0 : key;
            const float lg = (dot_h(qs, K + (size_t)ks * 128, 16) + dot_h(qs + 128, KR + (size_t)ks * 64, 8)) * SC192;
            attn_chunk(a, key, lg, V, 128, lane); }
        store_o((h16*)(F.ws + WS_OMIX) + (size_t)t * DM + 512 + h * 128, a, lane);
        LDS_WAIT(); asm volatile("" ::: "memory"); }
}
__device__ __forceinline__ void nsa_attn_phase(Frame& F) { int lane = F.lane; asm volatile("" : "+v"(lane));
    LAS float* qs = (LAS float*)(F.lds + F.wave * 16384);
    WAVE_ITEMS(it, S * 4) { const int t = it >> 2, h = it & 3, cur = t >> 6;
        load_q(qs, (const h16*)(F.ws + WS_CQROPE + (size_t)h * HEADBUF) + (size_t)t * 128, 128, lane);
        const h16* KS = (const h16*)(F.ws + WS_KSLC); const h16* VS = (const h16*)(F.ws + WS_VSLC); const h16* KW = (const h16*)(F.ws + WS_KWIN); const h16* VW = (const h16*)(F.ws + WS_VWIN);
        const int* sel = (const int*)(F.ws + WS_NSASEL) + (size_t)t * 16;
        AttnAcc a; attn_init(a);
        for (int r = 0; r < 16; ++r) { const int blk = sel[r]; if (blk < 0 || blk > cur) continue;
            const int s = blk * 64 + lane; const int key = (s <= t) ? s : -1;
            const float lg = dot_h(qs, KS + (size_t)(key < 0 ? 0 : key) * 128, 16) * SC128;
            attn_chunk(a, key, lg, VS, 128, lane); }
        AttnAcc w; attn_init(w);
        const int lo = t >= 511 ? t - 511 : 0;
        for (int c = lo >> 6; c * 64 <= t; ++c) { const int s = c * 64 + lane; const int key = (s <= t && s >= lo) ? s : -1;
            const float lg = dot_h(qs, KW + (size_t)(key < 0 ? 0 : key) * 128, 16) * SC128;
            attn_chunk(w, key, lg, VW, 128, lane); }
        const float* gl = (const float*)(F.ws + WS_SMALL) + (size_t)t * 32 + h * 3;
        const float g0 = 1.0f / (1.0f + __expf(-gl[0])), g1 = 1.0f / (1.0f + __expf(-gl[1])), g2 = 1.0f / (1.0f + __expf(-gl[2]));
        const float* oc = (const float*)(F.ws + WS_OCMP) + ((size_t)t * 4 + h) * 128 + 2 * lane;
        const float ia = a.l > 0.f ? 1.0f / a.l : 0.f, iw = w.l > 0.f ? 1.0f / w.l : 0.f;
        half2v o; o[0] = (h16)(g0 * oc[0] + g1 * a.o0 * ia + g2 * w.o0 * iw); o[1] = (h16)(g0 * oc[1] + g1 * a.o1 * ia + g2 * w.o1 * iw);
        *(half2v*)((h16*)(F.ws + WS_OMIX) + (size_t)t * DM + 1024 + h * 128 + 2 * lane) = o;
        LDS_WAIT(); asm volatile("" ::: "memory"); }
}
__device__ __forceinline__ void dsa_attn_phase(Frame& F) { int lane = F.lane; asm volatile("" : "+v"(lane));
    LAS float* qs = (LAS float*)(F.lds + F.wave * 16384);
    WAVE_ITEMS(it, S * 4) { const int t = it >> 2, h = it & 3;
        const h16* K = (const h16*)(F.ws + WS_DK + (size_t)h * HEADBUF); const h16* V = (const h16*)(F.ws + WS_DV + (size_t)h * HEADBUF);
        load_q(qs, (const h16*)(F.ws + WS_DQ + (size_t)h * HEADBUF) + (size_t)t * 128, 128, lane);
        const int* list = (const int*)(F.ws + WS_DSALIST) + (size_t)t * 256;
        AttnAcc a; attn_init(a);
        for (int c = 0; c < 4; ++c) { int key = list[c * 64 + lane]; if (key > t) key = -1;
            const float lg = dot_h(qs, K + (size_t)(key < 0 ? 0 : key) * 128, 16) * SC128;
            attn_chunk(a, key, lg, V, 128, lane); }
        store_o((h16*)(F.ws + WS_OMIX) + (size_t)t * DM + 1536 + h * 128, a, lane);
        LDS_WAIT(); asm volatile("" ::: "memory"); }
}
__device__ __forceinline__ void mem_attn_phase(Frame& F, int l) { int lane = F.lane; asm volatile("" : "+v"(lane));
    LAS float* qs = (LAS float*)(F.lds + F.wave * 16384);
    WAVE_ITEMS(it, S * 4) { const int t = it >> 2, h = it & 3;
        const h16* K = (const h16*)(F.ws + WS_MK) + (size_t)((l * 4 + h) * MEMLEN) * 128; const h16* V = (const h16*)(F.ws + WS_MV) + (size_t)((l * 4 + h) * MEMLEN) * 128;
        load_q(qs, (const h16*)(F.ws + WS_MQ + (size_t)h * HEADBUF) + (size_t)t * 128, 128, lane);
        AttnAcc a; attn_init(a);
        for (int c = 0; c < 4; ++c) { const int key = c * 64 + lane;
            const float lg = dot_h(qs, K + (size_t)key * 128, 16) * SC128;
            attn_chunk(a, key, lg, V, 128, lane); }
        store_o((h16*)(F.ws + WS_MO) + (size_t)t * 512 + h * 128, a, lane);
        LDS_WAIT(); asm volatile("" ::: "memory"); }
}
namespace fa {
typedef short s16x4 __attribute__((ext_vector_type(4)));
typedef float f32x16 __attribute__((ext_vector_type(16)));
constexpr int SHM_K = 16384, SHM_V = 16384, SHM_KR = 8192;
constexpr int OFF_V = 0, OFF_K = 2 * SHM_V, OFF_KR = OFF_K + 2 * SHM_K, OFF_WS = OFF_KR + 2 * SHM_KR, OFF_TICKET = OFF_WS + NWAVES * 96 * 4;
enum { K_MLA = 0, K_MOBA, K_SLC, K_WIN, K_DSA, K_MEM, K_CMP };
#define FA_KSWZ(row, colB) ((row) * 256 + ((colB) ^ (((row) & 7) << 4)))
#define FA_KRSWZ(row, colB) ((row) * 128 + ((colB) ^ (((row) & 7) << 4)))
#define FA_SBAR() __builtin_amdgcn_sched_barrier(0)
__device__ __forceinline__ int v_st(int k, int c) { const int kk = (k & ~0xC) | ((k & 4) << 1) | ((k & 8) >> 1); return ((kk >> 3) * 4 + (c >> 5)) * 512 + ((kk & 7) * 32 + (c & 31)) * 2; }
__device__ __forceinline__ int v_rd_base(int lane) { return ((lane & 3) << 3) | (((lane >> 2) & 3) << 6) | (((lane >> 4) & 1) << 5) | (((lane >> 5) & 1) << 8); }
constexpr int v_rd_off(int d0, int ks, int half) { return d0 * 512 + ks * 4096 + half * 2048; }
__device__ __forceinline__ int crow(int r, int hi) { return (r & 3) + 8 * (r >> 2) + 4 * hi; }
__device__ __forceinline__ unsigned cvtpk(float lo, float hi) { half2v h; h[0] = (h16)lo; h[1] = (h16)hi; return __builtin_bit_cast(unsigned, h); }

__device__ __forceinline__ void mask_tile(f32x16& p0, f32x16& p1, int dq, unsigned W) {
    const float NEG = -__builtin_inff();
#pragma unroll
    for (int r = 0; r < 16; ++r) { const int c = (r & 3) + 8 * (r >> 2);
        if ((unsigned)(dq - c) >= W) p0[r] = NEG;
        if ((unsigned)(dq - c - 32) >= W) p1[r] = NEG; }
}
__device__ __forceinline__ void mask_all(f32x16& p0, f32x16& p1, bool keep) {
    const float NEG = -__builtin_inff();
#pragma unroll
    for (int r = 0; r < 16; ++r) { p0[r] = keep ? p0[r] : NEG; p1[r] = keep ? p1[r] : NEG; }
}
__device__ __forceinline__ void mask_bits(f32x16& p0, f32x16& p1, unsigned lo, unsigned hi_w, int hi) {
    const unsigned a = lo >> (4 * hi), b = hi_w >> (4 * hi); const unsigned NEGB = 0xFF800000u;
#pragma unroll
    for (int r = 0; r < 16; ++r) { const int c = (r & 3) + 8 * (r >> 2);
        const unsigned ma = (unsigned)__builtin_amdgcn_sbfe((int)a, c, 1), mb = (unsigned)__builtin_amdgcn_sbfe((int)b, c, 1);
        const float x0 = p0[r], x1 = p1[r];
        p0[r] = __uint_as_float((__float_as_uint(x0) & ma) | (NEGB & ~ma));
        p1[r] = __uint_as_float((__float_as_uint(x1) & mb) | (NEGB & ~mb)); }
}
__device__ __forceinline__ void partialSM(f32x16& p0, f32x16& p1, float& m_reg, float& mn, float& alpha, const float sc, const float C2) {
    float pmax = p0[0];
#pragma unroll
    for (int r = 1; r < 16; ++r) pmax = fmaxf(pmax, p0[r]);
#pragma unroll
    for (int r = 0; r < 16; ++r) pmax = fmaxf(pmax, p1[r]);
    { auto rr = __builtin_amdgcn_permlane32_swap(__float_as_uint(pmax), __float_as_uint(pmax), false, false);
      pmax = fmaxf(__uint_as_float(rr[0]), __uint_as_float(rr[1])); }
    if (__builtin_expect(__all((pmax - m_reg) * sc <= 8.0f), 1)) { mn = m_reg; alpha = 1.f; }
    else { mn = fmaxf(m_reg, pmax); alpha = __builtin_amdgcn_exp2f((m_reg - mn) * C2); m_reg = mn; }
    const float mnL = -mn * C2;
#pragma unroll
    for (int r = 0; r < 16; ++r) p0[r] = __builtin_amdgcn_exp2f(fmaf(p0[r], C2, mnL));
#pragma unroll
    for (int r = 0; r < 16; ++r) p1[r] = __builtin_amdgcn_exp2f(fmaf(p1[r], C2, mnL));
}
__device__ __forceinline__ void finishSM(const f32x16& p0, const f32x16& p1, float alpha, float& l_reg, half8& pa0, half8& pa1, half8& pa2, half8& pa3) {
    float ps = 0;
#pragma unroll
    for (int r = 0; r < 16; ++r) ps += p0[r];
#pragma unroll
    for (int r = 0; r < 16; ++r) ps += p1[r];
    { auto rr = __builtin_amdgcn_permlane32_swap(__float_as_uint(ps), __float_as_uint(ps), false, false);
      ps = __uint_as_float(rr[0]) + __uint_as_float(rr[1]); }
    l_reg = l_reg * alpha + ps;
#define FA_PK4(P, B_, OUT) do { unsigned a0 = cvtpk(P[B_ + 0], P[B_ + 1]), a1 = cvtpk(P[B_ + 2], P[B_ + 3]); unsigned b0 = cvtpk(P[B_ + 4], P[B_ + 5]), b1 = cvtpk(P[B_ + 6], P[B_ + 7]); \
        auto r0 = __builtin_amdgcn_permlane32_swap(a0, b0, false, false); auto r1 = __builtin_amdgcn_permlane32_swap(a1, b1, false, false); \
        u32x4 w = {r0[0], r1[0], r0[1], r1[1]}; OUT = __builtin_bit_cast(half8, w); } while (0)
    FA_PK4(p0, 0, pa0); FA_PK4(p0, 8, pa1); FA_PK4(p1, 0, pa2); FA_PK4(p1, 8, pa3);
#undef FA_PK4
}
template <bool MLA>
__device__ __forceinline__ void qkt(f32x16& p0, f32x16& p1, const LAS char* lds, int kboff, int kroff, int r32, int hi, const half8* qr, bool act) {
    if (!act) { const float NEG = -__builtin_inff();
#pragma unroll
        for (int r = 0; r < 16; ++r) { p0[r] = NEG; p1[r] = NEG; } return; }
#pragma unroll
    for (int r = 0; r < 16; ++r) { p0[r] = 0.f; p1[r] = 0.f; }
    const LAS char* kb[4];
#pragma unroll
    for (int dd = 0; dd < 4; ++dd) kb[dd] = lds + OFF_K + kboff + FA_KSWZ(r32, (dd * 16 + hi * 8) * 2);
#pragma unroll
    for (int d0 = 0; d0 < 8; ++d0) { const LAS char* a = kb[d0 & 3] + (d0 >> 2) * 128;
        const half8 b0 = *(const LAS half8*)a; const half8 b1 = *(const LAS half8*)(a + 32 * 256);
        p0 = __builtin_amdgcn_mfma_f32_32x32x16_f16(b0, qr[d0], p0, 0, 0, 0);
        p1 = __builtin_amdgcn_mfma_f32_32x32x16_f16(b1, qr[d0], p1, 0, 0, 0); }
    if constexpr (MLA) {
#pragma unroll
        for (int d0 = 0; d0 < 4; ++d0) { const LAS char* a = lds + OFF_KR + kroff + FA_KRSWZ(r32, (d0 * 16 + hi * 8) * 2);
            const half8 b0 = *(const LAS half8*)a; const half8 b1 = *(const LAS half8*)(a + 32 * 128);
            p0 = __builtin_amdgcn_mfma_f32_32x32x16_f16(b0, qr[8 + d0], p0, 0, 0, 0);
            p1 = __builtin_amdgcn_mfma_f32_32x32x16_f16(b1, qr[8 + d0], p1, 0, 0, 0); }
    }
}
__device__ __forceinline__ void pv_tile(f32x16* o, int vb0, half8 pa0, half8 pa1, half8 pa2, half8 pa3, bool act) {
    if (!act) return;
#define FA_TRRD(dst, off) asm volatile("ds_read_b64_tr_b16 %0, %1 offset:%2" : "=&v"(dst) : "v"(vb0), "i"(off) : "memory")
#define FA_H8(l, h) __builtin_bit_cast(half8, (short __attribute__((ext_vector_type(8)))){l[0], l[1], l[2], l[3], h[0], h[1], h[2], h[3]})
#define FA_PV_D0(d0) do { s16x4 l0, l1, l2, l3, h0, h1, h2, h3; constexpr int b_ = v_rd_off(d0, 0, 0); \
        FA_TRRD(l0, b_); FA_TRRD(h0, b_ + 2048); FA_TRRD(l1, b_ + 4096); FA_TRRD(h1, b_ + 6144); FA_TRRD(l2, b_ + 8192); FA_TRRD(h2, b_ + 10240); FA_TRRD(l3, b_ + 12288); FA_TRRD(h3, b_ + 14336); \
        asm volatile("s_waitcnt lgkmcnt(0)" ::: "memory"); FA_SBAR(); \
        o[d0] = __builtin_amdgcn_mfma_f32_32x32x16_f16(pa0, FA_H8(l0, h0), o[d0], 0, 0, 0); \
        o[d0] = __builtin_amdgcn_mfma_f32_32x32x16_f16(pa1, FA_H8(l1, h1), o[d0], 0, 0, 0); \
        o[d0] = __builtin_amdgcn_mfma_f32_32x32x16_f16(pa2, FA_H8(l2, h2), o[d0], 0, 0, 0); \
        o[d0] = __builtin_amdgcn_mfma_f32_32x32x16_f16(pa3, FA_H8(l3, h3), o[d0], 0, 0, 0); } while (0)
    FA_PV_D0(0); FA_PV_D0(1); FA_PV_D0(2); FA_PV_D0(3);
#undef FA_PV_D0
#undef FA_H8
#undef FA_TRRD
}
struct UnitArgs {
    const h16* Q; int qld;
    const h16* K; const h16* KR; const h16* V;
    h16* O; int old;
    int P0, j_lo, j_hi;
    const void* mk;
    const float* gate; int gidx;
    const float* ocmp;
    int epi;
};
template <int KIND>
__device__ __forceinline__ void run_unit(LAS char* lds, const UnitArgs& U, int tid_in) {
    constexpr bool MLA = KIND == K_MLA;
    int tid = tid_in; asm volatile("" : "+v"(tid));
    const int wid = __builtin_amdgcn_readfirstlane(tid >> 6), lane = tid & 63, r32 = lane & 31, hi = lane >> 5;
    const int sr = tid >> 4, sc = (tid & 15) * 8;
    const int qlo = U.P0 + wid * 32, rowpos = qlo + r32;
    const float sc_ = MLA ? SC192 : SC128; const float C2 = 1.4426950408889634f * sc_;
    LAS float* wsf = (LAS float*)(lds + OFF_WS) + wid * 96; LAS float* li_l = wsf; LAS float* al_l = wsf + 32; LAS float* g_l = wsf + 64;
    half8 qr[MLA ? 12 : 8];
    { const h16* qp = U.Q + (size_t)(wid * 32 + r32) * U.qld + hi * 8;
#pragma unroll
      for (int d0 = 0; d0 < (MLA ? 12 : 8); ++d0) qr[d0] = *(const half8*)(qp + d0 * 16); }
    unsigned mb0 = 0, mb1 = 0, mb2 = 0, mb3 = 0;
    if constexpr (KIND == K_MOBA) { const int* s = (const int*)U.mk + (size_t)rowpos * 16;
#pragma unroll
        for (int i = 0; i < 3; ++i) { const int b = s[i]; if (b >= 0) mb0 |= 1u << b; } }
    if constexpr (KIND == K_SLC) { const u32x4 m = *(const u32x4*)((const unsigned*)U.mk + (size_t)rowpos * 4); mb0 = m[0]; mb1 = m[1]; mb2 = m[2]; mb3 = m[3]; }
    const int nvis_row = rowpos >= 31 ? ((rowpos - 31) >> 4) + 1 : 0;
    const int NT = U.j_hi - U.j_lo;
    half8 st_k0, st_k1, st_v0, st_v1, st_kr; unsigned dm_lo = 0, dm_hi = 0, dn_lo = 0, dn_hi = 0;
    const int kws = FA_KSWZ(sr, sc * 2), vst0 = v_st(sr, sc), vst1 = v_st(32 + sr, sc), krw = FA_KRSWZ(tid >> 3, (tid & 7) * 16);
    const int vb0 = (int)(unsigned)(size_t)(lds + OFF_V) + v_rd_base(lane);
#define FA_LOADT(j) do { const int k0_ = (j) * 64; st_k0 = *(const half8*)(U.K + (size_t)(k0_ + sr) * 128 + sc); st_k1 = *(const half8*)(U.K + (size_t)(k0_ + 32 + sr) * 128 + sc); \
        st_v0 = *(const half8*)(U.V + (size_t)(k0_ + sr) * 128 + sc); st_v1 = *(const half8*)(U.V + (size_t)(k0_ + 32 + sr) * 128 + sc); \
        if constexpr (MLA) st_kr = *(const half8*)(U.KR + (size_t)(k0_ + (tid >> 3)) * 64 + (tid & 7) * 8); \
        if constexpr (KIND == K_DSA) { const unsigned long long w_ = ((const unsigned long long*)U.mk)[(size_t)rowpos * 128 + (j)]; dn_lo = (unsigned)w_; dn_hi = (unsigned)(w_ >> 32); } } while (0)
#define FA_WRITET(bf) do { *(LAS half8*)(lds + OFF_K + (bf) * SHM_K + kws) = st_k0; *(LAS half8*)(lds + OFF_K + (bf) * SHM_K + kws + 32 * 256) = st_k1; \
        *(LAS half8*)(lds + OFF_V + (bf) * SHM_V + vst0) = st_v0; *(LAS half8*)(lds + OFF_V + (bf) * SHM_V + vst1) = st_v1; \
        if constexpr (MLA) *(LAS half8*)(lds + OFF_KR + (bf) * SHM_KR + krw) = st_kr; } while (0)
    float m_reg = -1e30f, l_reg = 0.f; f32x16 o[4];
#pragma unroll
    for (int d = 0; d < 4; ++d)
#pragma unroll
        for (int r = 0; r < 16; ++r) o[d][r] = 0.f;
    FA_LOADT(U.j_lo); asm volatile("s_waitcnt vmcnt(0)" ::: "memory"); FA_WRITET(0); dm_lo = dn_lo; dm_hi = dn_hi;
    __syncthreads();
    f32x16 pA0, pA1; float mnA, alA; half8 pa0, pa1, pa2, pa3;
#define FA_STEP(t) do { const int kb_ = (U.j_lo + (t)) * 64; int bsel_ = (t) & 1; asm volatile("" : "+v"(bsel_)); \
        bool act_ = kb_ <= qlo + 31; if constexpr (KIND == K_WIN) act_ = act_ && (kb_ + 63 >= qlo - 511); if constexpr (KIND == K_MEM) act_ = true; if constexpr (KIND == K_CMP) act_ = kb_ < (qlo >> 4) + 1; \
        qkt<MLA>(pA0, pA1, lds, bsel_ * SHM_K, bsel_ * SHM_KR, r32, hi, qr, act_); \
        if (act_) { \
            if constexpr (KIND == K_MLA) { if (kb_ + 63 > qlo) mask_tile(pA0, pA1, rowpos - kb_ - 4 * hi, 0x40000000u); } \
            if constexpr (KIND == K_WIN) { if (kb_ + 63 > qlo || kb_ <= qlo + 31 - 512) mask_tile(pA0, pA1, rowpos - kb_ - 4 * hi, 512u); } \
            if constexpr (KIND == K_MOBA) { const int blk_ = kb_ >> 8; if (blk_ == (U.P0 >> 8)) { if (kb_ + 63 > qlo) mask_tile(pA0, pA1, rowpos - kb_ - 4 * hi, 0x40000000u); } else mask_all(pA0, pA1, (mb0 >> blk_) & 1u); } \
            if constexpr (KIND == K_SLC) { const int b_ = kb_ >> 6; const unsigned w_ = (b_ < 32) ? mb0 : (b_ < 64) ? mb1 : (b_ < 96) ? mb2 : mb3; mask_all(pA0, pA1, (w_ >> (b_ & 31)) & 1u); \
                if (kb_ + 63 > qlo) mask_tile(pA0, pA1, rowpos - kb_ - 4 * hi, 0x40000000u); } \
            if constexpr (KIND == K_DSA) mask_bits(pA0, pA1, dm_lo, dm_hi, hi); \
            if constexpr (KIND == K_CMP) mask_tile(pA0, pA1, nvis_row - 1 - kb_ - 4 * hi, 0x40000000u); \
            partialSM(pA0, pA1, m_reg, mnA, alA, sc_, C2); \
            if (__any(alA < 1.f)) { if (hi == 0) al_l[r32] = alA; asm volatile("s_waitcnt lgkmcnt(0)" ::: "memory"); \
                _Pragma("unroll") for (int d_ = 0; d_ < 4; ++d_) _Pragma("unroll") for (int r = 0; r < 16; ++r) o[d_][r] *= al_l[crow(r, hi)]; } \
            finishSM(pA0, pA1, alA, l_reg, pa0, pa1, pa2, pa3); FA_SBAR(); \
            pv_tile(o, vb0 + bsel_ * SHM_V, pa0, pa1, pa2, pa3, true); } } while (0)
    for (int t = 0; t < NT; ++t) {
        if (t + 1 < NT) FA_LOADT(U.j_lo + t + 1);
        FA_SBAR();
        FA_STEP(t);
        FA_SBAR();
        if (t + 1 < NT) { asm volatile("s_waitcnt vmcnt(0)" ::: "memory"); FA_WRITET((t + 1) & 1); dm_lo = dn_lo; dm_hi = dn_hi; }
        __syncthreads();
    }
    float rs = l_reg > 0.f ? 1.0f / l_reg : 0.f;
    if (U.epi != 0) { const float gl = U.gate[(size_t)rowpos * 32 + U.gidx]; rs *= 1.0f / (1.0f + __expf(-gl));
        if (U.epi == 1) { const float g0 = U.gate[(size_t)rowpos * 32 + U.gidx - 1]; if (hi == 0) g_l[r32] = 1.0f / (1.0f + __expf(-g0)); } }
    if (hi == 0) li_l[r32] = rs;
    asm volatile("s_waitcnt lgkmcnt(0)" ::: "memory");
#pragma unroll
    for (int r = 0; r < 16; ++r) { const int orow = wid * 32 + crow(r, hi); const float rli = li_l[crow(r, hi)]; const float g0 = (U.epi == 1) ? g_l[crow(r, hi)] : 0.f;
#pragma unroll
        for (int d0 = 0; d0 < 4; ++d0) { float v = o[d0][r] * rli;
            if (U.epi == 1) v += g0 * U.ocmp[(size_t)(U.P0 + orow) * 512 + d0 * 32 + r32];
            const float vn = __shfl_xor(v, 1);
            if ((r32 & 1) == 0) { unsigned* op = (unsigned*)(U.O + (size_t)orow * U.old + d0 * 32 + r32);
                if (U.epi == 2) { const half2v pv = __builtin_bit_cast(half2v, *op); *op = cvtpk(v + (float)pv[0], vn + (float)pv[1]); }
                else *op = cvtpk(v, vn); } } }
    __syncthreads();
#undef FA_LOADT
#undef FA_WRITET
#undef FA_STEP
}
}

namespace dsx {
constexpr int IK_STAGE = 256;
__device__ __forceinline__ void score_phase(Frame& F) {
    int lane = F.lane; asm volatile("" : "+v"(lane));
    LAS char* lds = (LAS char*)F.lds; unsigned char* ws = F.ws;
    const int wid = F.wave, r32 = lane & 31, hi = lane >> 5;
    const int tid = wid * 64 + lane;
    for (int n = blockIdx.x; n < 1152; n += F.G) {
        int g = 0;
#pragma unroll
        for (int k = 1; k < 8; ++k) if (n >= 16 * k * (k + 1)) g = k;
        const int r = n - 16 * g * (g + 1), qt = 32 * g + r / (g + 1), kc = r % (g + 1);
        const int t0 = 32 * qt + 4 * wid;
        const int kend = min(kc * 1024 + 1024, 32 * qt + 32);
        half8 a[2][4]; float wv[2][16];
#pragma unroll
        for (int tl = 0; tl < 2; ++tl) { const int t = t0 + 2 * tl + (r32 >> 4); const h16* iq = (const h16*)(ws + WS_IQ) + (size_t)t * 1024 + (r32 & 15) * 64 + hi * 8;
#pragma unroll
            for (int d0 = 0; d0 < 4; ++d0) a[tl][d0] = *(const half8*)(iq + d0 * 16);
#pragma unroll
            for (int rr = 0; rr < 16; ++rr) { const int head = (rr & 3) + 8 * ((rr >> 2) & 1) + 4 * hi; wv[tl][rr] = ((const float*)(ws + WS_SMALL))[(size_t)(t0 + 2 * tl + (rr >> 3)) * 32 + 12 + head] * (0.25f * 0.125f); } }
        for (int ks = kc * 1024; ks < kend; ks += IK_STAGE) {
            const int nk = min(IK_STAGE, kend - ks);
            __syncthreads();
#pragma unroll
            for (int i = 0; i < 4; ++i) { const int idx = tid + 512 * i, row = idx >> 3, ch = idx & 7;
                if (row < nk) { const half8 v = *(const half8*)((const h16*)(ws + WS_IK) + (size_t)(ks + row) * 64 + ch * 8); *(LAS half8*)(lds + row * 128 + ((ch * 16) ^ ((row & 7) << 4))) = v; } }
            __syncthreads();
            for (int sub = 0; sub < nk; sub += 32) {
                const int row = sub + r32; half8 b[4];
#pragma unroll
                for (int d0 = 0; d0 < 4; ++d0) b[d0] = *(const LAS half8*)(lds + row * 128 + (((d0 * 2 + hi) * 16) ^ ((row & 7) << 4)));
#pragma unroll
                for (int tl = 0; tl < 2; ++tl) {
                    fa::f32x16 c;
#pragma unroll
                    for (int rr = 0; rr < 16; ++rr) c[rr] = 0.f;
#pragma unroll
                    for (int d0 = 0; d0 < 4; ++d0) c = __builtin_amdgcn_mfma_f32_32x32x16_f16(a[tl][d0], b[d0], c, 0, 0, 0);
                    float s0 = 0.f, s1 = 0.f;
#pragma unroll
                    for (int rr = 0; rr < 8; ++rr) { s0 += wv[tl][rr] * fmaxf(c[rr], 0.f); s1 += wv[tl][8 + rr] * fmaxf(c[8 + rr], 0.f); }
                    auto sw = __builtin_amdgcn_permlane32_swap(__float_as_uint(s0), __float_as_uint(s1), false, false);
                    const float tot = __uint_as_float(sw[0]) + __uint_as_float(sw[1]);
                    ((float*)(ws + WS_SCORES))[(size_t)(t0 + 2 * tl + hi) * S + ks + sub + r32] = tot;
                }
            }
        }
    }
    __syncthreads();
}
}

namespace nsx {
__device__ __forceinline__ void mask16(fa::f32x16& p, int dq) {
    const float NEG = -__builtin_inff();
#pragma unroll
    for (int r = 0; r < 16; ++r) { const int c = (r & 3) + 8 * (r >> 2); if (dq - c < 0) p[r] = NEG; }
}
__device__ __forceinline__ void imp_select_unit(unsigned char* ws, LAS float* impL  , int unit, int lane_in) {
    int lane = lane_in; asm volatile("" : "+v"(lane));
    const int r32 = lane & 31, hi = lane >> 5, t0 = unit * 32, row = t0 + r32;
    const int nvis = row >= 31 ? ((row - 31) >> 4) + 1 : 0;
    const int nvmax = (t0 >> 4) + 1;
    const int NHT = (nvmax + 31) >> 5;
    const float C2 = 1.4426950408889634f * SC128;
    const h16* kc = (const h16*)(ws + WS_KC16);
    float m[4], l[4];
#pragma unroll
    for (int h = 0; h < 4; ++h) { m[h] = -1e30f; l[h] = 0.f; }
    fa::f32x16 p; half8 kf[8], qf[8];
#define NSX_LOADK(ht) do { const h16* kp_ = kc + (size_t)((ht) * 32 + r32) * 128 + hi * 8; _Pragma("unroll") for (int d0 = 0; d0 < 8; ++d0) kf[d0] = *(const half8*)(kp_ + d0 * 16); } while (0)
#define NSX_QK(h) do { const h16* qp_ = (const h16*)(ws + WS_CQRAW + (size_t)(h) * HEADBUF) + (size_t)row * 128 + hi * 8; _Pragma("unroll") for (int d0 = 0; d0 < 8; ++d0) qf[d0] = *(const half8*)(qp_ + d0 * 16); \
        _Pragma("unroll") for (int r = 0; r < 16; ++r) p[r] = 0.f; \
        _Pragma("unroll") for (int d0 = 0; d0 < 8; ++d0) p = __builtin_amdgcn_mfma_f32_32x32x16_f16(kf[d0], qf[d0], p, 0, 0, 0); } while (0)
    for (int ht = 0; ht < NHT; ++ht) {
        NSX_LOADK(ht);
#pragma unroll
        for (int h = 0; h < 4; ++h) {
            NSX_QK(h);
            mask16(p, nvis - 1 - ht * 32 - 4 * hi);
            float pmax = p[0];
#pragma unroll
            for (int r = 1; r < 16; ++r) pmax = fmaxf(pmax, p[r]);
            { auto rr = __builtin_amdgcn_permlane32_swap(__float_as_uint(pmax), __float_as_uint(pmax), false, false); pmax = fmaxf(__uint_as_float(rr[0]), __uint_as_float(rr[1])); }
            const float mn = fmaxf(m[h], pmax), al = __builtin_amdgcn_exp2f((m[h] - mn) * C2), mnL = -mn * C2;
            float ps = 0.f;
#pragma unroll
            for (int r = 0; r < 16; ++r) ps += __builtin_amdgcn_exp2f(fmaf(p[r], C2, mnL));
            { auto rr = __builtin_amdgcn_permlane32_swap(__float_as_uint(ps), __float_as_uint(ps), false, false); ps = __uint_as_float(rr[0]) + __uint_as_float(rr[1]); }
            l[h] = l[h] * al + ps; m[h] = mn;
        }
    }
    float mL[4], il[4];
#pragma unroll
    for (int h = 0; h < 4; ++h) { mL[h] = -m[h] * C2; il[h] = l[h] > 0.f ? 1.0f / l[h] : 0.f; }
#pragma unroll
    for (int i = 0; i < 64; ++i) impL[i * 64 + lane] = 0.f;
    float carry = 0.f;
    for (int ht = 0; ht < NHT; ++ht) {
        {
            NSX_LOADK(ht);
            float G[4], L[4];
#pragma unroll
            for (int g = 0; g < 4; ++g) { G[g] = 0.f; L[g] = 0.f; }
#pragma unroll
            for (int h = 0; h < 4; ++h) {
                NSX_QK(h);
                mask16(p, nvis - 1 - ht * 32 - 4 * hi);
#pragma unroll
                for (int g = 0; g < 4; ++g) {
                    const float a0 = __builtin_amdgcn_exp2f(fmaf(p[4 * g], C2, mL[h])), a1 = __builtin_amdgcn_exp2f(fmaf(p[4 * g + 1], C2, mL[h])), a2 = __builtin_amdgcn_exp2f(fmaf(p[4 * g + 2], C2, mL[h])), a3 = __builtin_amdgcn_exp2f(fmaf(p[4 * g + 3], C2, mL[h]));
                    G[g] += ((a0 + a1) + (a2 + a3)) * il[h]; L[g] += a3 * il[h];
                }
            }
#pragma unroll
            for (int g = 0; g < 4; ++g) {
                const float A = g == 0 ? carry : L[g - 1], B = L[g];
                auto rr = __builtin_amdgcn_permlane32_swap(__float_as_uint(A), __float_as_uint(B), false, false);
                const float prev = hi ? __uint_as_float(rr[0]) : __uint_as_float(rr[1]);
                impL[(4 * ht + g) * 64 + lane] = G[g] + prev;
            }
            carry = L[3];
        }
    }
#undef NSX_LOADK
#undef NSX_QK
    LDS_WAIT(); asm volatile("" ::: "memory");
    const int cur = row >> 6;
    unsigned key[64];
#pragma unroll
    for (int i = 0; i < 64; ++i) { const int b = 8 * (i >> 2) + 2 * (i & 3) + hi;
        const unsigned vb = (__float_as_uint(impL[i * 64 + lane]) & 0xFFFFFF80u) | (unsigned)(127 - b);
        const bool forced = (b == 0) || (b == cur) || (b == cur - 1);
        key[i] = b > cur ? 0u : (forced ? (0x7F800000u | (unsigned)(127 - b)) : vb); }
    unsigned prev = 0xFFFFFFFFu, m0 = 0u, m1 = 0u, m2 = 0u, m3 = 0u;
    for (int rnd = 0; rnd < 16; ++rnd) {
        unsigned best = 0u;
#pragma unroll
        for (int i = 0; i < 64; ++i) { const unsigned c = key[i] < prev ? key[i] : 0u; best = best > c ? best : c; }
        { auto rr = __builtin_amdgcn_permlane32_swap(best, best, false, false); best = rr[0] > rr[1] ? rr[0] : rr[1]; }
        if (best != 0u) { const unsigned b = 127u - (best & 127u), bit = 1u << (b & 31u);
            m0 |= (b < 32u) ? bit : 0u; m1 |= (b >= 32u && b < 64u) ? bit : 0u; m2 |= (b >= 64u && b < 96u) ? bit : 0u; m3 |= (b >= 96u) ? bit : 0u; }
        prev = best;
    }
    if (hi == 0) { u32x4 mk = {m0, m1, m2, m3}; *(u32x4*)((unsigned*)(ws + WS_NSAMASK) + (size_t)row * 4) = mk; }
}
}

constexpr int CW_QUEUE = 8192;
__device__ __forceinline__ int fa_ticket(Frame& F, unsigned* head) {
    LAS int* tk = (LAS int*)(F.lds + fa::OFF_TICKET);
    if (F.tid == 0) *tk = (int)__hip_atomic_fetch_add(head, 1u, __ATOMIC_RELAXED, __HIP_MEMORY_SCOPE_AGENT);
    __syncthreads();
    const int u = *tk;
    __syncthreads();
    return u;
}
__device__ __forceinline__ void fa_mixer_phase(Frame& F, int l) {
    LAS char* lds = (LAS char*)F.lds; unsigned char* ws = F.ws;
    for (;;) {
        const int u = fa_ticket(F, F.ctl + CW_QUEUE + 64 * l);
        if (u >= 512) break;
        const int qb = 31 - (u >> 4), type = (u >> 2) & 3, h = u & 3, P0 = qb * 256;
        if (!((FA_MASK >> type) & 1)) continue;
        fa::UnitArgs U; U.P0 = P0; U.j_lo = 0; U.j_hi = (P0 + 255) / 64 + 1; U.KR = nullptr; U.mk = nullptr; U.gate = nullptr; U.gidx = 0; U.ocmp = nullptr; U.epi = 0; U.old = DM;
        if (type == 0) {
            U.Q = (const h16*)(ws + WS_Q192) + ((size_t)h * S + P0) * 192; U.qld = 192; U.K = (const h16*)(ws + WS_KN + (size_t)h * HEADBUF); U.KR = (const h16*)(ws + WS_BKR); U.V = (const h16*)(ws + WS_BV + (size_t)h * HEADBUF);
            U.O = (h16*)(ws + WS_OMIX) + (size_t)P0 * DM + 512 + h * 128;
            fa::run_unit<fa::K_MLA>(lds, U, F.tid);
        } else if (type == 1) {
            U.Q = (const h16*)(ws + WS_CQROPE + (size_t)h * HEADBUF) + (size_t)P0 * 128; U.qld = 128; U.K = (const h16*)(ws + WS_KSLC); U.V = (const h16*)(ws + WS_VSLC);
            U.O = (h16*)(ws + WS_OMIX) + (size_t)P0 * DM + 1024 + h * 128; U.mk = ws + WS_NSAMASK; U.gate = (const float*)(ws + WS_SMALL); U.gidx = h * 3 + 1; U.epi = 2;
            fa::run_unit<fa::K_SLC>(lds, U, F.tid);
            U.K = (const h16*)(ws + WS_KWIN); U.V = (const h16*)(ws + WS_VWIN); U.j_lo = P0 >= 511 ? (P0 - 511) / 64 : 0; U.gidx = h * 3 + 2; U.epi = 2;
            fa::run_unit<fa::K_WIN>(lds, U, F.tid);
        } else if (type == 2) {
            U.Q = (const h16*)(ws + WS_AQ + (size_t)h * HEADBUF) + (size_t)P0 * 128; U.qld = 128; U.K = (const h16*)(ws + WS_AK + (size_t)h * HEADBUF); U.V = (const h16*)(ws + WS_AV + (size_t)h * HEADBUF);
            U.O = (h16*)(ws + WS_OMIX) + (size_t)P0 * DM + h * 128; U.mk = (const int*)(ws + WS_MOBASEL) + h * 4;
            fa::run_unit<fa::K_MOBA>(lds, U, F.tid);
        } else {
            U.Q = (const h16*)(ws + WS_DQ + (size_t)h * HEADBUF) + (size_t)P0 * 128; U.qld = 128; U.K = (const h16*)(ws + WS_DK + (size_t)h * HEADBUF); U.V = (const h16*)(ws + WS_DV + (size_t)h * HEADBUF);
            U.O = (h16*)(ws + WS_OMIX) + (size_t)P0 * DM + 1536 + h * 128; U.mk = ws + WS_DSAMASK;
            fa::run_unit<fa::K_DSA>(lds, U, F.tid);
        }
    }
}
__device__ __forceinline__ void fa_cmp_phase(Frame& F) {
    LAS char* lds = (LAS char*)F.lds; unsigned char* ws = F.ws;
    for (int u = blockIdx.x; u < 128; u += F.G) {
        const int qb = 31 - (u >> 2), h = u & 3, P0 = qb * 256;
        fa::UnitArgs U; U.P0 = P0; U.j_lo = 0; U.j_hi = ((((P0 + 224) >> 4) + 1) + 63) >> 6; U.KR = nullptr; U.mk = nullptr; U.ocmp = nullptr; U.old = DM;
        U.Q = (const h16*)(ws + WS_CQRAW + (size_t)h * HEADBUF) + (size_t)P0 * 128; U.qld = 128; U.K = (const h16*)(ws + WS_KC16); U.V = (const h16*)(ws + WS_VC16);
        U.O = (h16*)(ws + WS_OMIX) + (size_t)P0 * DM + 1024 + h * 128; U.gate = (const float*)(ws + WS_SMALL); U.gidx = h * 3; U.epi = 3;
        fa::run_unit<fa::K_CMP>(lds, U, F.tid);
    }
}
__device__ __forceinline__ void nsa_imp_phase(Frame& F) {
    if (F.wave == 0) for (int u = blockIdx.x; u < 256; u += F.G) nsx::imp_select_unit(F.ws, (LAS float*)F.lds, u, F.lane);
}
__device__ __forceinline__ void fa_mem_phase(Frame& F, int l) {
    LAS char* lds = (LAS char*)F.lds; unsigned char* ws = F.ws;
    for (int u = blockIdx.x; u < 128; u += F.G) {
        const int qb = u >> 2, h = u & 3, P0 = qb * 256;
        fa::UnitArgs U; U.P0 = P0; U.j_lo = 0; U.j_hi = 4; U.KR = nullptr; U.mk = nullptr; U.gate = nullptr; U.gidx = 0; U.ocmp = nullptr; U.epi = 0;
        U.Q = (const h16*)(ws + WS_MQ + (size_t)h * HEADBUF) + (size_t)P0 * 128; U.qld = 128;
        U.K = (const h16*)(ws + WS_MK) + (size_t)((l * 4 + h) * MEMLEN) * 128; U.V = (const h16*)(ws + WS_MV) + (size_t)((l * 4 + h) * MEMLEN) * 128;
        U.O = (h16*)(ws + WS_MO) + (size_t)P0 * 512 + h * 128; U.old = 512;
        fa::run_unit<fa::K_MEM>(lds, U, F.tid);
    }
}

enum { PHB_P0, PHB_KMEAN, PHB_CMP2, PHB_GATE, PHB_SCORE, PHB_CMPSEL, PHB_TOPK, PHB_MOBA, PHB_MLA, PHB_NSA, PHB_DSA, PHB_MEMA, PHB_LN, PHB_GMKV, PHB_GSWIGLU, PHB_GWIN, PHB_GUQ, PHB_GUKV, PHB_GY, PHB_GMQ, PHB_GRESID };
#ifndef SKIPMASK
#define SKIPMASK 0u
#endif
constexpr int SLOTS = 7, NSTEPS = 2 + 16 * SLOTS;
struct Args { const float* in[19]; float* out; unsigned char* ws; int lo, hi; };
__global__ void __launch_bounds__(NTHREADS, 2) mk_fwd(Args args) {
    extern __shared__ __attribute__((aligned(16))) unsigned char lds_raw[];
    Frame F;
    F.lds = (LAS unsigned char*)lds_raw;
    F.MISC = (volatile LAS unsigned*)(F.lds + MISC_OFF);
    F.tid = threadIdx.x; F.lane = F.tid & 63; F.wave = __builtin_amdgcn_readfirstlane(F.tid >> 6);
    F.G = gridDim.x; F.ws = args.ws; F.ctl = (unsigned*)(args.ws + WS_CTL); F.out = args.out;
#pragma unroll
    for (int i = 0; i < 19; ++i) F.in[i] = args.in[i];
    for (int u = F.tid; u < (LDS_BYTES - LDSCTL_OFF) / 4; u += NTHREADS) ((LAS unsigned*)(F.lds + LDSCTL_OFF))[u] = 0u;
    __syncthreads();
    const int lo = args.lo, hi = args.hi;
    XcdBarrier bar; bar.bar = F.ctl + CW_BAR; bar.x = 0; bar.st = nullptr;
    if (hi - lo > 1) bar = xcd_barrier_post(F.ctl + CW_BAR, F.MISC + 8);
#define PH(name, call) do { if (!(SKIPMASK & (1u << PHB_##name))) { call; } } while (0)
#define IN(k) (lo <= (k) && (k) < hi)
#define END(k) do { if (hi > (k) + 1) xcd_barrier(bar); } while (0)
    unsigned char* ws = args.ws;
    const float* xf = (const float*)(ws + WS_XF); float* z = (float*)(ws + WS_Z); const h16* xh = (const h16*)(ws + WS_XH);

    if (IN(0)) { PH(P0, p0_prologue(F)); END(0); }
    if (IN(1)) {
        pg8::Gemm g{(const h16*)(ws + WS_MEMH), (const h16*)(ws + WS_WMKV), MEMLEN, DEPTH * 1024, DM}; pg8::StaticOrder So; So.init(MEMLEN, DEPTH * 1024, F.G, (int)blockIdx.x);
        EpiProj<JOB_MKV> E{ws, 0};
        PH(GMKV, (pg8::gemm_phase<EpiProj<JOB_MKV>, pg8::StaticOrder, true, true>(F.lds, g, So, E)));
        END(1);
    }
    for (int sb = 0; sb < 16; ++sb) {
        const int l = sb >> 2, kind = sb & 3, base = 2 + sb * SLOTS;
        if (hi <= base || lo >= base + SLOTS) continue;
        const h16* resA; const h16* resB; int resK; float resS; int lnidx;
        if (kind == 0 || kind == 3) {
            const int f = kind == 0 ? 0 : 1;
            resA = (const h16*)(ws + WS_HB); resB = (const h16*)(ws + WS_WD) + (size_t)(l * 2 + f) * DM * DFF; resK = DFF; resS = 0.5f; lnidx = kind;
            if (IN(base)) {
                pg8::Gemm g{xh, (const h16*)(ws + WS_WGU) + (size_t)(l * 2 + f) * 2 * DFF * DM, S, 2 * DFF, DM}; pg8::StaticOrder So; So.init(S, 2 * DFF, F.G, (int)blockIdx.x);
                EpiSwiglu E{(h16*)(ws + WS_HB)};
                PH(GSWIGLU, (pg8::gemm_phase<EpiSwiglu, pg8::StaticOrder, true, true>(F.lds, g, So, E)));
                END(base);
            }
        } else if (kind == 1) {
            resA = (const h16*)(ws + WS_OMIX); resB = (const h16*)(ws + WS_WOUT) + (size_t)l * DM * DM; resK = DM; resS = 1.0f; lnidx = 1;
            if (IN(base)) {
                pg8::Gemm g{xh, (const h16*)(ws + WS_WIN) + (size_t)l * NIN * DM, S, NIN, DM}; pg8::StaticOrder So; So.init(S, NIN, F.G, (int)blockIdx.x);
                EpiProj<JOB_WIN> E{ws, 0};
                PH(GWIN, (pg8::gemm_phase<EpiProj<JOB_WIN>, pg8::StaticOrder, true, true>(F.lds, g, So, E)));
                END(base);
            }
            if (IN(base + 1)) {
                { pg8::Gemm g{(const h16*)(ws + WS_BCQ), (const h16*)(ws + WS_WUQ) + (size_t)l * 768 * 512, S, 768, 512}; pg8::StaticOrder So; So.init(S, 768, F.G, (int)blockIdx.x);
                  EpiProj<JOB_UQ> E{ws, 0}; PH(GUQ, (pg8::gemm_phase<EpiProj<JOB_UQ>, pg8::StaticOrder, true, true>(F.lds, g, So, E))); }
                { pg8::Gemm g{(const h16*)(ws + WS_BCKV), (const h16*)(ws + WS_WUKV) + (size_t)l * 1024 * 512, S, 1024, 512}; pg8::StaticOrder So; So.init(S, 1024, F.G, (int)blockIdx.x);
                  EpiProj<JOB_UKV> E{ws, 0}; PH(GUKV, (pg8::gemm_phase<EpiProj<JOB_UKV>, pg8::StaticOrder, true, true>(F.lds, g, So, E))); }
                for (int br = 0; br < 2; ++br) {
                  pg8::Gemm g{(const h16*)(ws + (br ? WS_VCMP : WS_KCMP)), (const h16*)(ws + WS_WC1) + (size_t)(l * 2 + br) * 256 * 2048, 512, 256, 2048}; pg8::StaticOrder So; So.init(512, 256, F.G, (int)blockIdx.x);
                  EpiProj<JOB_Y> E{ws, br}; PH(GY, (pg8::gemm_phase<EpiProj<JOB_Y>, pg8::StaticOrder, true, true>(F.lds, g, So, E))); }
                __syncthreads();
                PH(KMEAN, moba_kmean_phase(F));
                END(base + 1);
            }
            if (IN(base + 2)) { PH(CMP2, nsa_cmp2_phase(F, l)); PH(GATE, moba_gate_phase(F)); dsx::score_phase(F); END(base + 2); }
            if (IN(base + 3)) {
#if USE_FA
                fa_cmp_phase(F); nsa_imp_phase(F);
#else
                PH(CMPSEL, nsa_cmp_select_phase(F));
#endif
                PH(TOPK, dsa_topk_phase(F)); END(base + 3); }
            if (IN(base + 4)) {
#if USE_FA
                fa_mixer_phase(F, l);
                if (!(FA_MASK & 1)) mla_attn_phase(F);
                if (!(FA_MASK & 2)) nsa_attn_phase(F);
                if (!(FA_MASK & 4)) moba_attn_phase(F);
                if (!(FA_MASK & 8)) dsa_attn_phase(F);
#else
                PH(MOBA, moba_attn_phase(F)); PH(MLA, mla_attn_phase(F)); PH(NSA, nsa_attn_phase(F)); PH(DSA, dsa_attn_phase(F));
#endif
                END(base + 4); }
        } else {
            resA = (const h16*)(ws + WS_MO); resB = (const h16*)(ws + WS_WMO) + (size_t)l * DM * 512; resK = 512; resS = 1.0f; lnidx = 2;
            if (IN(base)) {
                pg8::Gemm g{xh, (const h16*)(ws + WS_WMQ) + (size_t)l * 512 * DM, S, 512, DM}; pg8::StaticOrder So; So.init(S, 512, F.G, (int)blockIdx.x);
                EpiProj<JOB_MQ> E{ws, 0};
                PH(GMQ, (pg8::gemm_phase<EpiProj<JOB_MQ>, pg8::StaticOrder, true, true>(F.lds, g, So, E)));
                END(base);
            }
            if (IN(base + 1)) {
#if USE_FA
                if (FA_MASK & 16) fa_mem_phase(F, l); else mem_attn_phase(F, l);
#else
                PH(MEMA, mem_attn_phase(F, l));
#endif
                END(base + 1); }
        }
        if (IN(base + 5)) {
            pg8::Gemm g{resA, resB, S, DM, resK}; pg8::StaticOrder So; So.init(S, DM, F.G, (int)blockIdx.x);
            EpiResid E{xf, z, resS};
            PH(GRESID, (pg8::gemm_phase<EpiResid, pg8::StaticOrder, true, true>(F.lds, g, So, E)));
            END(base + 5);
        }
        if (IN(base + 6)) {
            const float* g = (const float*)(ws + WS_LNG) + (size_t)(l * 4 + lnidx) * DM; const float* b = (const float*)(ws + WS_LNB) + (size_t)(l * 4 + lnidx) * DM;
            PH(LN, ln_phase(F, z, g, b, sb == 15 ? F.out : (float*)(ws + WS_XF), (h16*)(ws + WS_XH)));
            END(base + 6);
        }
    }
#undef IN
#undef END
}

extern "C" void kernel_launch(void* const* d_in, const int* in_sizes, int n_in, void* d_out, int out_size, void* d_ws, size_t ws_size, hipStream_t stream) {
    static int grid = 0;
    if (grid == 0) {
        if (n_in != 19 || out_size != S * DM || ws_size < WS_END) { fprintf(stderr, "kernel_launch: unexpected shapes (n_in %d, out %d, ws %zu < %zu)\n", n_in, out_size, ws_size, (size_t)WS_END); grid = -1; return; }
        int dev = 0, cus = 0, per_cu = 0;
        if (hipGetDevice(&dev) != hipSuccess || hipDeviceGetAttribute(&cus, hipDeviceAttributeMultiprocessorCount, dev) != hipSuccess) { grid = -1; return; }
        if (hipFuncSetAttribute((const void*)mk_fwd, hipFuncAttributeMaxDynamicSharedMemorySize, LDS_BYTES) != hipSuccess) { fprintf(stderr, "kernel_launch: hipFuncSetAttribute failed\n"); grid = -1; return; }
        if (hipOccupancyMaxActiveBlocksPerMultiprocessor(&per_cu, (const void*)mk_fwd, NTHREADS, LDS_BYTES) != hipSuccess || per_cu < 1) { fprintf(stderr, "kernel_launch: occupancy query says %d\n", per_cu); }
        (void)hipGetLastError();
        grid = cus;
    }
    if (grid < 0) return;
    if (hipMemsetAsync((char*)d_ws + WS_CTL, 0, CTL_BYTES, stream) != hipSuccess) return;
    Args a{};
    for (int i = 0; i < 19; ++i) a.in[i] = (const float*)d_in[i];
    a.out = (float*)d_out; a.ws = (unsigned char*)d_ws;
#if MK_STEP_LAUNCHES
    for (int st = 0; st < NSTEPS; ++st) {
        if (st >= 2) { const int sb = (st - 2) / SLOTS, slot = (st - 2) % SLOTS, kind = sb & 3;
            const bool live = slot >= 5 || slot == 0 || (kind == 1 && slot <= 4) || (kind == 2 && slot == 1);
            if (!live) continue; }
        a.lo = st; a.hi = st + 1;
        hipLaunchKernelGGL(mk_fwd, dim3(grid), dim3(NTHREADS), LDS_BYTES, stream, a);
    }
#else
    a.lo = 0; a.hi = NSTEPS;
    hipLaunchKernelGGL(mk_fwd, dim3(grid), dim3(NTHREADS), LDS_BYTES, stream, a);
#endif
}
```

Before: 13.31 ms.

## Merge MLA up-projections, split-K compression GEMMs and k-mean into one work list

Measured after the change: 11.70 ms. -12.2%, faster.

```diff
diff --git a/kernel.hip b/kernel.hip
--- a/kernel.hip
+++ b/kernel.hip
@@ -2,6 +2,9 @@
 #include <cstdio>
 #include <cstdint>
 
+#ifndef PROBE_P0
+#define PROBE_P0 1
+#endif
 #ifndef USE_FA
 #define USE_FA 1
 #endif
@@ -79,8 +82,8 @@
 constexpr size_t WS_SSQQ = WS_IK + (size_t)S * 64 * 2;
 constexpr size_t WS_SSQKV = WS_SSQQ + (size_t)S * 8 * 4;
 constexpr size_t WS_YK   = WS_SSQKV + (size_t)S * 8 * 4;
-constexpr size_t WS_YV   = WS_YK + (size_t)512 * 256 * 4;
-constexpr size_t WS_KC   = WS_YV + (size_t)512 * 256 * 4;
+constexpr size_t WS_YV   = WS_YK + (size_t)4 * 512 * 256 * 4;
+constexpr size_t WS_KC   = WS_YV + (size_t)4 * 512 * 256 * 4;
 constexpr size_t WS_VC   = WS_KC + (size_t)512 * 128 * 4;
 constexpr size_t WS_CBIAS = WS_VC + (size_t)512 * 128 * 4;
 constexpr size_t WS_KMEAN = WS_CBIAS + (size_t)DEPTH * 2 * 128 * 4;
@@ -135,7 +138,11 @@
 __host__ __device__ __forceinline__ void stage_rc(int b, int& R, int& C) { const int st = b / 1024, sb = b % 1024, swz = sb ^ (((sb >> 9) & 1) << 5); R = (st >> 1) * 16 + swz / 64; C = (st & 1) * 32 + (swz % 64) / 2; }
 __host__ __device__ __forceinline__ int perm32(int rho) { const int n = rho >> 4, i = rho & 15; return 8 * (i >> 2) + 4 * n + (i & 3); }
 struct Unit { int pm, pn; };
-struct Gemm { const h16* A; const h16* Bt; int M, N, K; };
+struct Gemm { const h16* A; const h16* Bt; int M, N, K; int lda = 0, ldb = 0; };
+struct OneUnit { int pm, pn; bool valid;
+    __device__ __forceinline__ bool next(int i, Unit& u) const { if (i != 0 || !valid) return false; u.pm = pm; u.pn = pn; return true; }
+    __device__ __forceinline__ void a_ready(const Unit&) const {}
+    __device__ __forceinline__ void done(const Unit&) const {} };
 struct StaticOrder {
     int nM, nN, nwg, G, c;
     __host__ __device__ void init(int M, int N, int G_, int c_) { nM = M / BM; nN = N / BM; nwg = nM * nN; G = G_; c = c_; }
@@ -152,14 +159,14 @@
 __device__ __forceinline__ void gemm_phase(LAS unsigned char* lds, const Gemm g, const Sched& S, const Epi& E) {
     int tid_ = threadIdx.x; asm volatile("" : "+v"(tid_));
     const int tid = tid_, wid = __builtin_amdgcn_readfirstlane(tid >> 6), lane = tid & 63, wr = wid >> 2, wc = wid & 3, fr = lane & 15, fq = lane >> 4;
-    const int K = g.K, nt = K / BK;
+    const int K = g.K, nt = K / BK, lda = g.lda ? g.lda : K, ldb = g.ldb ? g.ldb : K;
     unsigned voffA[2], voffB[2];
 #pragma unroll
     for (int i = 0; i < 2; ++i) { int R, C; stage_rc(tid * 16 + i * 8192, R, C); const int Rb = Epi::PERM ? ((R & ~31) + perm32(R & 31)) : R;
-        voffA[i] = (unsigned)(R * K + C) * 2u; voffB[i] = (unsigned)(Rb * K + C) * 2u; }
+        voffA[i] = (unsigned)(R * lda + C) * 2u; voffB[i] = (unsigned)(Rb * ldb + C) * 2u; }
     const size_t kstep = (size_t)(BK * 2);
-    const size_t hstep = (size_t)HALF * K * 2;
-    const size_t tstep = 2 * hstep;
+    const size_t hstepA = (size_t)HALF * lda * 2, hstepB = (size_t)HALF * ldb * 2;
+    const size_t tstepA = 2 * hstepA, tstepB = 2 * hstepB;
     const unsigned ldsw = (unsigned)wid * 1024u;
     const int aoff = lds_byte(wr * 64 + fr, fq * 8), boff = lds_byte(wc * 32 + fr, fq * 8);
 #define PG8_SA(b, h) (((b) * 2 + (h)) * HTB)
@@ -186,24 +193,24 @@
 #pragma unroll
                 for (int n = 0; n < 2; ++n) acc[a][b][m][n] = (f32x4){0.f, 0.f, 0.f, 0.f};
     half8 At[4][2], B0[2][2], B1[2][2];
-    const char* cA = (const char*)g.A + (size_t)cur.pm * tstep; const char* cB = (const char*)g.Bt + (size_t)cur.pn * tstep;
+    const char* cA = (const char*)g.A + (size_t)cur.pm * tstepA; const char* cB = (const char*)g.Bt + (size_t)cur.pn * tstepB;
     S.a_ready(cur);
     if constexpr (SP2) {
-        PG8_STAGE(PG8_SB(0, 0), cB, voffB); PG8_STAGE(PG8_SB(0, 1), cB + hstep, voffB); PG8_STAGE(PG8_SA(0, 0), cA, voffA); PG8_STAGE(PG8_SA(0, 1), cA + hstep, voffA);
+        PG8_STAGE(PG8_SB(0, 0), cB, voffB); PG8_STAGE(PG8_SB(0, 1), cB + hstepB, voffB); PG8_STAGE(PG8_SA(0, 0), cA, voffA); PG8_STAGE(PG8_SA(0, 1), cA + hstepA, voffA);
         if (wr == 1) PG8_BAR;
         PG8_WAIT_V(2); PG8_BAR;
-        PG8_STAGE(PG8_SB(1, 0), cB + kstep, voffB); PG8_STAGE(PG8_SA(1, 0), cA + kstep, voffA); PG8_STAGE(PG8_SB(1, 1), cB + hstep + kstep, voffB);
+        PG8_STAGE(PG8_SB(1, 0), cB + kstep, voffB); PG8_STAGE(PG8_SA(1, 0), cA + kstep, voffA); PG8_STAGE(PG8_SB(1, 1), cB + hstepB + kstep, voffB);
         PG8_WAIT_V(6); PG8_BAR;
     } else {
-        PG8_STAGE(PG8_SB(0, 0), cB, voffB); PG8_STAGE(PG8_SA(0, 0), cA, voffA); PG8_STAGE(PG8_SB(0, 1), cB + hstep, voffB); PG8_STAGE(PG8_SA(0, 1), cA + hstep, voffA);
+        PG8_STAGE(PG8_SB(0, 0), cB, voffB); PG8_STAGE(PG8_SA(0, 0), cA, voffA); PG8_STAGE(PG8_SB(0, 1), cB + hstepB, voffB); PG8_STAGE(PG8_SA(0, 1), cA + hstepA, voffA);
         if (wr == 1) PG8_BAR;
         PG8_WAIT_V(4); PG8_BAR;
-        PG8_STAGE(PG8_SB(1, 0), cB + kstep, voffB); PG8_STAGE(PG8_SA(1, 0), cA + kstep, voffA); PG8_STAGE(PG8_SB(1, 1), cB + hstep + kstep, voffB);
+        PG8_STAGE(PG8_SB(1, 0), cB + kstep, voffB); PG8_STAGE(PG8_SA(1, 0), cA + kstep, voffA); PG8_STAGE(PG8_SB(1, 1), cB + hstepB + kstep, voffB);
         PG8_WAIT_V(6); PG8_BAR;
     }
     for (;;) {
         const bool has_next = S.next(ui + 1, nxt);
-        const char* nA = has_next ? (const char*)g.A + (size_t)nxt.pm * tstep : cA; const char* nB = has_next ? (const char*)g.Bt + (size_t)nxt.pn * tstep : cB;
+        const char* nA = has_next ? (const char*)g.A + (size_t)nxt.pm * tstepA : cA; const char* nB = has_next ? (const char*)g.Bt + (size_t)nxt.pn * tstepB : cB;
         for (int t = 0; t < nt; t += 2) {
             const bool last = (t == nt - 2);
             const char* a1 = cA + (size_t)(t + 1) * kstep;
@@ -211,30 +218,30 @@
             const char* a3 = a2 + kstep; const char* b3 = b2 + kstep;
             if (last && has_next) S.a_ready(nxt);
             if constexpr (SP2) {
-            PG8_LDB(B0, 0, 0); PG8_LDB(B1, 0, 1); PG8_SCHED; PG8_LDA(At, 0, 0); PG8_STAGE(PG8_SA(1, 1), a1 + hstep, voffA);
+            PG8_LDB(B0, 0, 0); PG8_LDB(B1, 0, 1); PG8_SCHED; PG8_LDA(At, 0, 0); PG8_STAGE(PG8_SA(1, 1), a1 + hstepA, voffA);
             PG8_WAIT_V(8); PG8_WAIT_L(0); PG8_BAR; PG8_MMA(0, 0, At, B0); PG8_MMA(0, 1, At, B1); PG8_BAR; PG8_SCHED;
-            PG8_LDA(At, 0, 1); PG8_STAGE(PG8_SB(0, 0), b2, voffB); PG8_STAGE(PG8_SB(0, 1), b2 + hstep, voffB); PG8_STAGE(PG8_SA(0, 0), a2, voffA);
+            PG8_LDA(At, 0, 1); PG8_STAGE(PG8_SB(0, 0), b2, voffB); PG8_STAGE(PG8_SB(0, 1), b2 + hstepB, voffB); PG8_STAGE(PG8_SA(0, 0), a2, voffA);
             PG8_WAIT_V(8); PG8_WAIT_L(0); PG8_BAR; PG8_MMA(1, 0, At, B0); PG8_MMA(1, 1, At, B1); PG8_BAR; PG8_SCHED;
-            PG8_LDB(B0, 1, 0); PG8_LDB(B1, 1, 1); PG8_SCHED; PG8_LDA(At, 1, 0); PG8_STAGE(PG8_SA(0, 1), a2 + hstep, voffA);
+            PG8_LDB(B0, 1, 0); PG8_LDB(B1, 1, 1); PG8_SCHED; PG8_LDA(At, 1, 0); PG8_STAGE(PG8_SA(0, 1), a2 + hstepA, voffA);
             PG8_WAIT_V(8); PG8_WAIT_L(0); PG8_BAR; PG8_MMA(0, 0, At, B0); PG8_MMA(0, 1, At, B1); PG8_BAR; PG8_SCHED;
-            PG8_LDA(At, 1, 1); PG8_STAGE(PG8_SB(1, 0), b3, voffB); PG8_STAGE(PG8_SB(1, 1), b3 + hstep, voffB); PG8_STAGE(PG8_SA(1, 0), a3, voffA);
+            PG8_LDA(At, 1, 1); PG8_STAGE(PG8_SB(1, 0), b3, voffB); PG8_STAGE(PG8_SB(1, 1), b3 + hstepB, voffB); PG8_STAGE(PG8_SA(1, 0), a3, voffA);
             PG8_WAIT_V(8); PG8_WAIT_L(0); PG8_BAR; PG8_MMA(1, 0, At, B0); PG8_MMA(1, 1, At, B1); PG8_BAR; PG8_SCHED;
             } else {
-            PG8_LDB(B0, 0, 0); PG8_SCHED; PG8_LDA(At, 0, 0); PG8_STAGE(PG8_SA(1, 1), a1 + hstep, voffA);
+            PG8_LDB(B0, 0, 0); PG8_SCHED; PG8_LDA(At, 0, 0); PG8_STAGE(PG8_SA(1, 1), a1 + hstepA, voffA);
             PG8_WAIT_L(8); PG8_BAR; PG8_WAIT_L(0); PG8_MMA(0, 0, At, B0); PG8_BAR; PG8_SCHED;
             PG8_LDB(B1, 0, 1); PG8_STAGE(PG8_SB(0, 0), b2, voffB);
             PG8_BAR; PG8_WAIT_L(0); PG8_MMA(0, 1, At, B1); PG8_BAR;
             PG8_LDA(At, 0, 1); PG8_STAGE(PG8_SA(0, 0), a2, voffA);
             PG8_BAR; PG8_WAIT_L(0); PG8_MMA(1, 0, At, B0); PG8_BAR; PG8_SCHED;
-            PG8_STAGE(PG8_SB(0, 1), b2 + hstep, voffB);
+            PG8_STAGE(PG8_SB(0, 1), b2 + hstepB, voffB);
             PG8_WAIT_V(6); PG8_BAR; PG8_MMA(1, 1, At, B1); PG8_BAR;
-            PG8_LDB(B0, 1, 0); PG8_SCHED; PG8_LDA(At, 1, 0); PG8_STAGE(PG8_SA(0, 1), a2 + hstep, voffA);
+            PG8_LDB(B0, 1, 0); PG8_SCHED; PG8_LDA(At, 1, 0); PG8_STAGE(PG8_SA(0, 1), a2 + hstepA, voffA);
             PG8_WAIT_L(8); PG8_BAR; PG8_WAIT_L(0); PG8_MMA(0, 0, At, B0); PG8_BAR; PG8_SCHED;
             PG8_LDB(B1, 1, 1); PG8_STAGE(PG8_SB(1, 0), b3, voffB);
             PG8_BAR; PG8_WAIT_L(0); PG8_MMA(0, 1, At, B1); PG8_BAR;
             PG8_LDA(At, 1, 1); PG8_STAGE(PG8_SA(1, 0), a3, voffA);
             PG8_BAR; PG8_WAIT_L(0); PG8_MMA(1, 0, At, B0); PG8_BAR; PG8_SCHED;
-            PG8_STAGE(PG8_SB(1, 1), b3 + hstep, voffB);
+            PG8_STAGE(PG8_SB(1, 1), b3 + hstepB, voffB);
             PG8_WAIT_V(6); PG8_BAR; PG8_MMA(1, 1, At, B1); PG8_BAR;
             }
         }
@@ -439,7 +446,7 @@
         d.p0 = (h16*)(ws + WS_KN + (size_t)t * HEADBUF) + 64 * hs; d.p1 = (h16*)(ws + WS_BV + (size_t)t * HEADBUF) + 64 * hs;
         d.ssq = (float*)(ws + WS_SSQKV);
     } else if constexpr (JOB == JOB_Y) {
-        d.f32p = (float*)(ws + (aux ? WS_YV : WS_YK)); d.ld = 256;
+        d.f32p = (float*)(ws + ((aux & 1) ? WS_YV : WS_YK)) + (size_t)(aux >> 1) * 512 * 256; d.ld = 256;
     } else if constexpr (JOB == JOB_MQ) {
         d.p0 = (h16*)(ws + WS_MQ + (size_t)(2 * t) * HEADBUF) + 64 * hs; d.p1 = (h16*)(ws + WS_MQ + (size_t)(2 * t + 1) * HEADBUF) + 64 * hs;
     } else {
@@ -545,21 +552,30 @@
         default: return (long)k * DM + np;
     }
 }
-__device__ __forceinline__ void p0_transpose_item(const WJob& J, LAS float* scr, int item, int lane) {
-    const int nblk = J.NP / 32, kb = item / nblk, nb = item % nblk, k0 = 64 * kb, n0 = 32 * nb;
-#pragma unroll 8
-    for (int i = 0; i < 32; ++i) { const int kk = 2 * i + (lane >> 5); const long so = wsrc(J.kind, k0 + kk, n0 + (lane & 31));
-        float v = so >= 0 ? J.W[so] : 0.f; if (J.kscale) v *= J.kscale[k0 + kk]; scr[kk * 33 + (lane & 31)] = v; }
+__device__ __forceinline__ void p0_transpose_item(const WJob& J, LAS unsigned* scr, int item, int lane) {
+    const int nblk = J.NP / 64, kb = item / nblk, nb = item % nblk, k0 = 64 * kb, n0 = 64 * nb;
+    const int kp = lane >> 4, nq = lane & 15;
+    const long s0 = wsrc(J.kind, 0, n0 + 4 * nq); const long kstride = wsrc(J.kind, 1, n0 + 4 * nq) - s0;
+    f32x4 v[16];
+#pragma unroll
+    for (int p = 0; p < 8; ++p) { const int k = k0 + 8 * p + 2 * kp;
+        if (s0 >= 0) { v[2 * p] = *(const f32x4*)(J.W + s0 + (long)k * kstride); v[2 * p + 1] = *(const f32x4*)(J.W + s0 + (long)(k + 1) * kstride); }
+        else { v[2 * p] = (f32x4){0.f, 0.f, 0.f, 0.f}; v[2 * p + 1] = (f32x4){0.f, 0.f, 0.f, 0.f}; } }
+#pragma unroll
+    for (int p = 0; p < 8; ++p) { const int k = 8 * p + 2 * kp; f32x4 x = v[2 * p], y = v[2 * p + 1];
+        if (J.kscale) { const float sa = J.kscale[k0 + k], sb = J.kscale[k0 + k + 1]; x = x * sa; y = y * sb; }
+#pragma unroll
+        for (int i = 0; i < 4; ++i) { half2v h; h[0] = (h16)x[i]; h[1] = (h16)y[i]; scr[(4 * nq + i) * 33 + (k >> 1)] = __builtin_bit_cast(unsigned, h); } }
     LDS_WAIT(); asm volatile("" ::: "memory");
-    const int c = lane & 7;
-#pragma unroll
-    for (int j = 0; j < 4; ++j) { const int n = (lane >> 3) + 8 * j; const LAS float* s = scr + (8 * c) * 33 + n;
-        half8 o; o[0] = (h16)s[0]; o[1] = (h16)s[33]; o[2] = (h16)s[66]; o[3] = (h16)s[99]; o[4] = (h16)s[132]; o[5] = (h16)s[165]; o[6] = (h16)s[198]; o[7] = (h16)s[231];
-        *(half8*)(J.dst + (size_t)(n0 + n) * J.K + k0 + 8 * c) = o; }
+    const int c = lane & 7, nn = lane >> 3;
+#pragma unroll
+    for (int j = 0; j < 8; ++j) { const int n = nn + 8 * j; const LAS unsigned* s = scr + n * 33 + 4 * c;
+        u32x4 o = {s[0], s[1], s[2], s[3]};
+        *(u32x4*)(J.dst + (size_t)(n0 + n) * J.K + k0 + 8 * c) = o; }
     LDS_WAIT(); asm volatile("" ::: "memory");
 }
-constexpr int WK_ITEMS[WK_N] = { 2 * DFF * DM / 2048, 2 * DFF * DM / 2048, DM * DFF / 2048, DM * DFF / 2048, NIN * DM / 2048, DM * DM / 2048, 768 * 512 / 2048, 1024 * 512 / 2048,
-                                 256 * 2048 / 2048, 256 * 2048 / 2048, 512 * DM / 2048, 1024 * DM / 2048, DM * 512 / 2048 };
+constexpr int WK_ITEMS[WK_N] = { 2 * DFF * DM / 4096, 2 * DFF * DM / 4096, DM * DFF / 4096, DM * DFF / 4096, NIN * DM / 4096, DM * DM / 4096, 768 * 512 / 4096, 1024 * 512 / 4096,
+                                 256 * 2048 / 4096, 256 * 2048 / 4096, 512 * DM / 4096, 1024 * DM / 4096, DM * 512 / 4096 };
 constexpr int wk_items_per_layer() { int s = 0; for (int i = 0; i < WK_N; ++i) s += WK_ITEMS[i]; return s; }
 constexpr int IPL = wk_items_per_layer();
 __device__ __forceinline__ WJob wjob(Frame& F, int l, int kind) {
@@ -591,7 +607,7 @@
     sn = (float)ss; cs = (float)cc;
 }
 __device__ __forceinline__ void p0_prologue(Frame& F) { int lane = F.lane; asm volatile("" : "+v"(lane));
-    LAS float* scr = (LAS float*)(F.lds + F.wave * 16384);
+    LAS unsigned* scr = (LAS unsigned*)(F.lds + F.wave * 16384);
     const int gw = blockIdx.x * NWAVES + F.wave, NGW = F.G * NWAVES;
     for (int it = gw; it < DEPTH * IPL; it += NGW) {
         const int l = it / IPL; int r = it % IPL; int kind = 0;
@@ -681,11 +697,12 @@
 #define WAVE_ITEMS(it, total) for (int it = blockIdx.x * NWAVES + F.wave; it < (total); it += F.G * NWAVES)
 constexpr float SC128 = 0.08838834764831845f, SC192 = 0.07216878364870323f;
 
-__device__ __forceinline__ void moba_kmean_phase(Frame& F) { int lane = F.lane; asm volatile("" : "+v"(lane));
-    WAVE_ITEMS(it, 4 * 32) { const int h = it >> 5, n = it & 31; const h16* k = (const h16*)(F.ws + WS_AK + (size_t)h * HEADBUF) + (size_t)n * 256 * 128 + 2 * lane;
-        float s0 = 0.f, s1 = 0.f;
-        for (int r = 0; r < 256; ++r) { const half2v v = *(const half2v*)(k + (size_t)r * 128); s0 += (float)v[0]; s1 += (float)v[1]; }
-        float* o = (float*)(F.ws + WS_KMEAN) + (size_t)it * 128 + 2 * lane; o[0] = s0 * (1.f / 256.f); o[1] = s1 * (1.f / 256.f); }
+__device__ __forceinline__ void moba_kmean_phase(Frame& F, int slot) { int lane = F.lane; asm volatile("" : "+v"(lane));
+    const int it = slot * 8 + F.wave, h = it >> 5, n = it & 31; const h16* k = (const h16*)(F.ws + WS_AK + (size_t)h * HEADBUF) + (size_t)n * 256 * 128 + 2 * lane;
+    float s0 = 0.f, s1 = 0.f;
+#pragma unroll 16
+    for (int r = 0; r < 256; ++r) { const half2v v = *(const half2v*)(k + (size_t)r * 128); s0 += (float)v[0]; s1 += (float)v[1]; }
+    float* o = (float*)(F.ws + WS_KMEAN) + (size_t)it * 128 + 2 * lane; o[0] = s0 * (1.f / 256.f); o[1] = s1 * (1.f / 256.f);
 }
 __device__ __forceinline__ float gelu_tanh(float x) { const float u = 0.7978845608028654f * (x + 0.044715f * x * x * x); return 0.5f * x * (1.0f + tanhf(u)); }
 __device__ __forceinline__ void nsa_cmp2_phase(Frame& F, int l) { int lane = F.lane; asm volatile("" : "+v"(lane));
@@ -694,7 +711,10 @@
         const float* Y = (const float*)(F.ws + (br ? WS_YV : WS_YK)); const float* cb = (const float*)(F.ws + WS_CBIAS) + (l * 2 + br) * 128;
         const float* w2 = (const float*)(F.ws + WS_W2C) + (size_t)(l * 2 + br) * 128 * 128;
 #pragma unroll
-        for (int e = 0; e < 2; ++e) { const int n = lane + 64 * e; hs[n] = gelu_tanh(Y[(size_t)i * 256 + n] + Y[(size_t)(i + 1) * 256 + 128 + n] + cb[n]); }
+        for (int e = 0; e < 2; ++e) { const int n = lane + 64 * e; float a = cb[n];
+#pragma unroll
+            for (int ks = 0; ks < 4; ++ks) a += Y[(size_t)ks * 512 * 256 + (size_t)i * 256 + n] + Y[(size_t)ks * 512 * 256 + (size_t)(i + 1) * 256 + 128 + n];
+            hs[n] = gelu_tanh(a); }
         LDS_WAIT(); asm volatile("" ::: "memory");
         float o0 = 0.f, o1 = 0.f;
         for (int k = 0; k < 128; ++k) { const float hv = hs[k]; o0 += hv * w2[k * 128 + lane]; o1 += hv * w2[k * 128 + 64 + lane]; }
@@ -1360,7 +1380,7 @@
     unsigned char* ws = args.ws;
     const float* xf = (const float*)(ws + WS_XF); float* z = (float*)(ws + WS_Z); const h16* xh = (const h16*)(ws + WS_XH);
 
-    if (IN(0)) { PH(P0, p0_prologue(F)); END(0); }
+    for (int rep_ = 0; rep_ < PROBE_P0; ++rep_) if (IN(0)) { PH(P0, p0_prologue(F)); END(0); }
     if (IN(1)) {
         pg8::Gemm g{(const h16*)(ws + WS_MEMH), (const h16*)(ws + WS_WMKV), MEMLEN, DEPTH * 1024, DM}; pg8::StaticOrder So; So.init(MEMLEN, DEPTH * 1024, F.G, (int)blockIdx.x);
         EpiProj<JOB_MKV> E{ws, 0};
@@ -1389,15 +1409,17 @@
                 END(base);
             }
             if (IN(base + 1)) {
-                { pg8::Gemm g{(const h16*)(ws + WS_BCQ), (const h16*)(ws + WS_WUQ) + (size_t)l * 768 * 512, S, 768, 512}; pg8::StaticOrder So; So.init(S, 768, F.G, (int)blockIdx.x);
-                  EpiProj<JOB_UQ> E{ws, 0}; PH(GUQ, (pg8::gemm_phase<EpiProj<JOB_UQ>, pg8::StaticOrder, true, true>(F.lds, g, So, E))); }
-                { pg8::Gemm g{(const h16*)(ws + WS_BCKV), (const h16*)(ws + WS_WUKV) + (size_t)l * 1024 * 512, S, 1024, 512}; pg8::StaticOrder So; So.init(S, 1024, F.G, (int)blockIdx.x);
-                  EpiProj<JOB_UKV> E{ws, 0}; PH(GUKV, (pg8::gemm_phase<EpiProj<JOB_UKV>, pg8::StaticOrder, true, true>(F.lds, g, So, E))); }
-                for (int br = 0; br < 2; ++br) {
-                  pg8::Gemm g{(const h16*)(ws + (br ? WS_VCMP : WS_KCMP)), (const h16*)(ws + WS_WC1) + (size_t)(l * 2 + br) * 256 * 2048, 512, 256, 2048}; pg8::StaticOrder So; So.init(512, 256, F.G, (int)blockIdx.x);
-                  EpiProj<JOB_Y> E{ws, br}; PH(GY, (pg8::gemm_phase<EpiProj<JOB_Y>, pg8::StaticOrder, true, true>(F.lds, g, So, E))); }
-                __syncthreads();
-                PH(KMEAN, moba_kmean_phase(F));
+                const int nb = (int)blockIdx.x, Gn = F.G;
+                for (int it = nb; it < 256; it += Gn) {
+                    if (it < 96) { pg8::Gemm g{(const h16*)(ws + WS_BCQ), (const h16*)(ws + WS_WUQ) + (size_t)l * 768 * 512, S, 768, 512}; pg8::OneUnit So{it / 3, it % 3, true};
+                        EpiProj<JOB_UQ> E{ws, 0}; pg8::gemm_phase<EpiProj<JOB_UQ>, pg8::OneUnit, true, true>(F.lds, g, So, E); }
+                    else if (it < 224) { const int i2 = it - 96; pg8::Gemm g{(const h16*)(ws + WS_BCKV), (const h16*)(ws + WS_WUKV) + (size_t)l * 1024 * 512, S, 1024, 512}; pg8::OneUnit So{i2 >> 2, i2 & 3, true};
+                        EpiProj<JOB_UKV> E{ws, 0}; pg8::gemm_phase<EpiProj<JOB_UKV>, pg8::OneUnit, true, true>(F.lds, g, So, E); }
+                    else if (it < 240) { const int i3 = it - 224, br = i3 & 1, pm = (i3 >> 1) & 1, ks = i3 >> 2;
+                        pg8::Gemm g{(const h16*)(ws + (br ? WS_VCMP : WS_KCMP)) + ks * 512, (const h16*)(ws + WS_WC1) + (size_t)(l * 2 + br) * 256 * 2048 + ks * 512, 512, 256, 512, 2048, 2048}; pg8::OneUnit So{pm, 0, true};
+                        EpiProj<JOB_Y> E{ws, br + 2 * ks}; pg8::gemm_phase<EpiProj<JOB_Y>, pg8::OneUnit, true, true>(F.lds, g, So, E); }
+                    else PH(KMEAN, moba_kmean_phase(F, it - 240));
+                }
                 END(base + 1);
             }
             if (IN(base + 2)) { PH(CMP2, nsa_cmp2_phase(F, l)); PH(GATE, moba_gate_phase(F)); dsx::score_phase(F); END(base + 2); }
```
